# Kernel optimization log

Hardware: AMD Instinct MI355X
Metric: run time of the kernel (lower is better)

## Reference

```python
"""Hybrid bidirectional encoder trunk: DEPTH layers of [half-step SwiGLU FFN] -> [parallel gated merge of three token mixers: bidirectional HGRN2 recurrence, gated short conv, 2-D neighbourhood attention] -> [half-step SwiGLU FFN], then a final RMSNorm.
The same parameters are applied to two request groups:
  x_prompt (BATCH, SEQ, D_MODEL)         -> y_prompt (BATCH, SEQ, D_MODEL)
  x_sample (DEC_BATCH, DEC_SEQ, D_MODEL) -> y_sample (DEC_BATCH, DEC_SEQ, D_MODEL)
Tokens form a grid with row = t // GRID_W, column = t % GRID_W.
"""
import jax, jax.numpy as jnp
from jax import lax
import numpy as np

D_MODEL = 1024
BATCH = 16
SEQ = 2048
DEPTH = 4
DEC_BATCH = 8
DEC_SEQ = 4096

GRID_W = 64
RMS_EPS = 1e-6
F_FLOOR = 1e-30
MASK_VALUE = -1e30
D_FF = 2816
HG_HEADS = 4
HG_DK = 128
HG_DV = 128
HG_KWIDTH = HG_HEADS * HG_DK
HG_WIDTH = HG_HEADS * HG_DV
HG_CHUNK = 64
CV_GROUPS = 4
CV_GROUP_DIM = 128
CV_WIDTH = CV_GROUPS * CV_GROUP_DIM
CONV_K = 3
NA_HEADS = 8
NA_DH = 64
NA_WIDTH = NA_HEADS * NA_DH
NA_KH = 8
NA_KW = 16
NA_QB = 16
NA_NQB = GRID_W // NA_QB
NA_KBW = NA_QB + NA_KW
NA_SCALE = NA_DH ** -0.5
IN_WIDTHS = (HG_KWIDTH, HG_WIDTH, HG_KWIDTH, HG_KWIDTH, HG_WIDTH,
             CV_WIDTH, CV_WIDTH, CV_WIDTH,
             NA_WIDTH, NA_WIDTH, NA_WIDTH,
             D_MODEL, D_MODEL, D_MODEL)
N_IN = sum(IN_WIDTHS)


def rmsnorm(x, gain):
    x32 = x.astype(jnp.float32)
    y = x32 * lax.rsqrt(jnp.mean(x32 * x32, axis=-1, keepdims=True) + RMS_EPS)
    return (y * gain.astype(jnp.float32)).astype(x.dtype)


def swiglu_ffn(x, norm_g, w_gu, w_down):
    h = rmsnorm(x, norm_g) @ w_gu
    a, b = jnp.split(h, 2, axis=-1)
    return (jax.nn.silu(a) * b) @ w_down


def hgrn2_lower_bounds(lb_logits):
    p = jax.nn.softmax(lb_logits.astype(jnp.float32), axis=1)
    return jnp.cumsum(p, axis=1) - p[:, :1]


def hgrn2_gates(z, lb):
    z32 = z.astype(jnp.float32)
    f = lb + (1.0 - lb) * jax.nn.sigmoid(z32)
    logf = jnp.log(jnp.maximum(f, F_FLOOR))
    k = (1.0 - lb) * jax.nn.sigmoid(-z32)
    return k, logf


def hgrn2_chunk_scan(q, k, v, logf):
    B, T, H, DK = q.shape
    DV = v.shape[-1]
    C = HG_CHUNK
    N = T // C

    def to_chunks(a):
        return a.reshape(B, N, C, H, a.shape[-1]).transpose(1, 0, 3, 2, 4)

    tri = jnp.asarray(np.tril(np.ones((C, C), dtype=bool)))[:, :, None]

    def step(S, inp):
        qc, kc, vc, lc = inp
        b = jnp.cumsum(lc, axis=2)
        o_inter = jnp.einsum('bhtk,bhkv->bhtv', qc * jnp.exp(b), S)
        diff = b[:, :, :, None, :] - b[:, :, None, :, :]
        decay = jnp.where(tri, jnp.exp(jnp.where(tri, diff, 0.0)), 0.0)
        A = jnp.einsum('bhtk,bhtsk->bhts', qc, decay * kc[:, :, None, :, :])
        o_intra = jnp.einsum('bhts,bhsv->bhtv', A, vc)
        b_end = b[:, :, -1, :]
        S = jnp.exp(b_end)[..., None] * S + jnp.einsum(
            'bhsk,bhsv->bhkv', kc * jnp.exp(b_end[:, :, None, :] - b), vc)
        return S, o_inter + o_intra

    S0 = jnp.zeros((B, H, DK, DV), jnp.float32)
    _, o = lax.scan(step, S0, (to_chunks(q), to_chunks(k), to_chunks(v), to_chunks(logf)))
    return o.transpose(1, 0, 3, 2, 4).reshape(B, T, H, DV)


def neighbourhood_attention(q, k, v, rpb):
    B, T, H, dh = q.shape
    rows = T // GRID_W
    kh = min(NA_KH, rows)
    qg = q.reshape(B, rows, NA_NQB, NA_QB, H, dh).transpose(1, 0, 2, 3, 4, 5)
    kg = k.reshape(B, rows, GRID_W, H, dh)
    vg = v.reshape(B, rows, GRID_W, H, dh)
    qcol = np.arange(GRID_W).reshape(NA_NQB, NA_QB)
    kstart = np.clip(np.arange(NA_NQB) * NA_QB - NA_KW // 2, 0, GRID_W - NA_KBW)
    kcol = kstart[:, None] + np.arange(NA_KBW)
    cs = np.clip(qcol - NA_KW // 2, 0, GRID_W - NA_KW)
    col_ok = jnp.asarray((kcol[:, None, :] >= cs[..., None]) & (kcol[:, None, :] < cs[..., None] + NA_KW))
    dc = np.clip(kcol[:, None, :] - qcol[..., None] + NA_KW - 1, 0, 2 * NA_KW - 2)
    rpb_col = rpb.astype(jnp.float32)[:, :, dc]

    def one_row(args):
        r, q_row = args
        rs = jnp.clip(r - kh // 2, 0, rows - kh)
        k_win = lax.dynamic_slice_in_dim(kg, rs, kh, axis=1)[:, :, kcol]
        v_win = lax.dynamic_slice_in_dim(vg, rs, kh, axis=1)[:, :, kcol]
        s = jnp.einsum('bjqhd,bajkhd->bhjqak', q_row, k_win).astype(jnp.float32) * NA_SCALE
        dr = rs + jnp.arange(kh) - r + NA_KH - 1
        bias = jnp.take(rpb_col, dr, axis=1).transpose(0, 2, 3, 1, 4)
        s = jnp.where(col_ok[:, :, None, :], s + bias, MASK_VALUE)
        p = jax.nn.softmax(s, axis=(-2, -1))
        o = jnp.einsum('bhjqak,bajkhd->bjqhd', p.astype(v_win.dtype), v_win)
        return o.reshape(B, GRID_W, H * dh)

    out = lax.map(one_row, (jnp.arange(rows), qg))
    return out.transpose(1, 0, 2, 3).reshape(B, T, H * dh)


def hybrid_mixer(u, layer_lb, w_in, hg_out_norm, w_hg_out, conv_w, conv_b, w_cv_out,
                 na_rpb, w_na_out, w_out):
    B, T, _ = u.shape
    proj = u @ w_in
    splits = np.cumsum(IN_WIDTHS)[:-1].tolist()
    (hq, hi, hzf, hzb, hg, ca, cb, cc, nq, nk, nv, g_hg, g_cv, g_na) = jnp.split(proj, splits, axis=-1)

    q = hq.reshape(B, T, HG_HEADS, HG_DK).astype(jnp.float32)
    v = hi.reshape(B, T, HG_HEADS, HG_DV).astype(jnp.float32)
    k_f, logf_f = hgrn2_gates(hzf.reshape(B, T, HG_HEADS, HG_DK), layer_lb[0].reshape(HG_HEADS, HG_DK))
    k_b, logf_b = hgrn2_gates(hzb.reshape(B, T, HG_HEADS, HG_DK), layer_lb[1].reshape(HG_HEADS, HG_DK))
    flip = lambda a: jnp.flip(a, axis=1)
    o = hgrn2_chunk_scan(q, k_f, v, logf_f) + flip(hgrn2_chunk_scan(flip(q), flip(k_b), flip(v), flip(logf_b)))
    o = o * lax.rsqrt(jnp.mean(o * o, axis=-1, keepdims=True) + RMS_EPS) \
        * hg_out_norm.astype(jnp.float32).reshape(HG_HEADS, HG_DV)
    o = o.reshape(B, T, HG_WIDTH) * jax.nn.silu(hg.astype(jnp.float32))
    y_hg = o.astype(u.dtype) @ w_hg_out

    z = cc * ca
    zc = lax.conv_general_dilated(z, conv_w[:, None, :].astype(z.dtype), window_strides=(1,),
                                  padding=((CONV_K // 2, CONV_K // 2),),
                                  dimension_numbers=('NWC', 'WIO', 'NWC'),
                                  feature_group_count=CV_WIDTH)
    y_cv = (cb * (zc + conv_b)) @ w_cv_out

    o_na = neighbourhood_attention(nq.reshape(B, T, NA_HEADS, NA_DH), nk.reshape(B, T, NA_HEADS, NA_DH),
                                   nv.reshape(B, T, NA_HEADS, NA_DH), na_rpb)
    y_na = o_na @ w_na_out

    m = jax.nn.sigmoid(g_hg) * y_hg + jax.nn.sigmoid(g_cv) * y_cv + jax.nn.sigmoid(g_na) * y_na
    return m @ w_out


def run_trunk(x, ffn1_norm, ffn1_w_gu, ffn1_w_down, mix_norm, w_in, hg_lb_logits, hg_out_norm,
              w_hg_out, conv_w, conv_b, w_cv_out, na_rpb, w_na_out, w_out,
              ffn2_norm, ffn2_w_gu, ffn2_w_down, final_norm):
    lb_all = hgrn2_lower_bounds(hg_lb_logits)
    for l in range(DEPTH):
        x = x + 0.5 * swiglu_ffn(x, ffn1_norm[l], ffn1_w_gu[l], ffn1_w_down[l])
        x = x + hybrid_mixer(rmsnorm(x, mix_norm[l]), lb_all[:, l], w_in[l], hg_out_norm[l], w_hg_out[l],
                             conv_w[l], conv_b[l], w_cv_out[l], na_rpb[l], w_na_out[l], w_out[l])
        x = x + 0.5 * swiglu_ffn(x, ffn2_norm[l], ffn2_w_gu[l], ffn2_w_down[l])
    return rmsnorm(x, final_norm)


def setup_inputs(seed: int = 0) -> dict:
    key = jax.random.key(seed)
    ks = jax.random.split(key, 24)
    nrm = lambda k, shape, scale: jax.random.normal(k, shape, jnp.float32) * scale
    L, D = DEPTH, D_MODEL
    return {
        'x_prompt': nrm(ks[0], (BATCH, SEQ, D), 1.0),
        'x_sample': nrm(ks[1], (DEC_BATCH, DEC_SEQ, D), 1.0),
        'ffn1_norm': 1.0 + nrm(ks[2], (L, D), 0.02),
        'ffn1_w_gu': nrm(ks[3], (L, D, 2 * D_FF), D ** -0.5),
        'ffn1_w_down': nrm(ks[4], (L, D_FF, D), D_FF ** -0.5),
        'mix_norm': 1.0 + nrm(ks[5], (L, D), 0.02),
        'w_in': nrm(ks[6], (L, D, N_IN), D ** -0.5),
        'hg_lb_logits': 1.0 + nrm(ks[7], (2, L, HG_KWIDTH), 0.1),
        'hg_out_norm': 1.0 + nrm(ks[8], (L, HG_WIDTH), 0.02),
        'w_hg_out': nrm(ks[9], (L, HG_WIDTH, D), HG_WIDTH ** -0.5),
        'conv_w': nrm(ks[10], (L, CONV_K, CV_WIDTH), CONV_K ** -0.5),
        'conv_b': nrm(ks[11], (L, CV_WIDTH), 0.01),
        'w_cv_out': nrm(ks[12], (L, CV_WIDTH, D), CV_WIDTH ** -0.5),
        'na_rpb': nrm(ks[13], (L, NA_HEADS, 2 * NA_KH - 1, 2 * NA_KW - 1), 0.1),
        'w_na_out': nrm(ks[14], (L, NA_WIDTH, D), NA_WIDTH ** -0.5),
        'w_out': nrm(ks[15], (L, D, D), D ** -0.5),
        'ffn2_norm': 1.0 + nrm(ks[16], (L, D), 0.02),
        'ffn2_w_gu': nrm(ks[17], (L, D, 2 * D_FF), D ** -0.5),
        'ffn2_w_down': nrm(ks[18], (L, D_FF, D), D_FF ** -0.5),
        'final_norm': 1.0 + nrm(ks[19], (D,), 0.02),
    }


def reference(x_prompt, x_sample, ffn1_norm, ffn1_w_gu, ffn1_w_down, mix_norm, w_in, hg_lb_logits,
              hg_out_norm, w_hg_out, conv_w, conv_b, w_cv_out, na_rpb, w_na_out, w_out,
              ffn2_norm, ffn2_w_gu, ffn2_w_down, final_norm):
    y_prompt = run_trunk(x_prompt, ffn1_norm, ffn1_w_gu, ffn1_w_down, mix_norm, w_in, hg_lb_logits,
                         hg_out_norm, w_hg_out, conv_w, conv_b, w_cv_out, na_rpb, w_na_out, w_out,
                         ffn2_norm, ffn2_w_gu, ffn2_w_down, final_norm)
    y_sample = run_trunk(x_sample, ffn1_norm, ffn1_w_gu, ffn1_w_down, mix_norm, w_in, hg_lb_logits,
                         hg_out_norm, w_hg_out, conv_w, conv_b, w_cv_out, na_rpb, w_na_out, w_out,
                         ffn2_norm, ffn2_w_gu, ffn2_w_down, final_norm)
    return (y_prompt, y_sample)
```

## Files before the change

### kernel.hip

```cpp
#include <hip/hip_runtime.h>
#include <hip/hip_cooperative_groups.h>
#include <cstdio>
#include <cstdint>
namespace cg = cooperative_groups;
#ifndef ONE_LAUNCH
#define ONE_LAUNCH 1
#endif
#ifndef REP_HG
#define REP_HG 1
#endif
#ifndef REP_NA
#define REP_NA 1
#endif
#ifndef REP_SYNC
#define REP_SYNC 1
#endif
#ifndef REP_GEMM
#define REP_GEMM 1
#endif
#ifndef REP_M3
#define REP_M3 1
#endif
namespace pg8 {
#define PG8_LAS __attribute__((address_space(3)))
typedef unsigned short bf16_t;
typedef short bf16x8 __attribute__((ext_vector_type(8)));
typedef float f32x4 __attribute__((ext_vector_type(4)));
typedef unsigned u32x4 __attribute__((ext_vector_type(4)));
constexpr int BM = 256, BK = 64, HALF = 128, HTB = HALF * BK * 2  , STAGE_BYTES = 8 * HTB, NXCD = 8, WGM = 8;

__host__ __device__ __forceinline__ int lds_byte(int r, int c) { const int st = (r >> 4) * 2 + (c >> 5), rr = r & 15, cc = c & 31, ob = rr * 64 + cc * 2; return st * 1024 + (ob ^ (((ob >> 9) & 1) << 5)); }
__host__ __device__ __forceinline__ void stage_rc(int b, int& R, int& C) { const int st = b / 1024, sb = b % 1024, swz = sb ^ (((sb >> 9) & 1) << 5); R = (st >> 1) * 16 + swz / 64; C = (st & 1) * 32 + (swz % 64) / 2; }
__host__ __device__ __forceinline__ int perm32(int rho) { const int n = rho >> 4, i = rho & 15; return 8 * (i >> 2) + 4 * n + (i & 3); }

struct Unit { int pm, pn; };
struct Gemm { const bf16_t* A; const bf16_t* Bt; int M, N, K; };

struct StaticOrder {
    int nM, nN, nwg, G, c;
    __host__ __device__ void init(int M, int N, int G_, int c_) { nM = M / BM; nN = N / BM; nwg = nM * nN; G = G_; c = c_; }
    __host__ __device__ bool next(int i, Unit& u) const {
        const long L = (long)i * G + c; if (L >= nwg) return false;
        int wgid = (int)L; { const int q = nwg / NXCD, r = nwg % NXCD, xcd = wgid % NXCD, off = wgid / NXCD; wgid = (xcd < r ? xcd * (q + 1) : r * (q + 1) + (xcd - r) * q) + off; }
        const int nig = WGM * nN, gid = wgid / nig, fm = gid * WGM, gsz = (nM - fm) < WGM ? (nM - fm) : WGM;
        u.pm = fm + ((wgid % nig) % gsz); u.pn = (wgid % nig) / gsz; return true;
    }
    __device__ __forceinline__ void a_ready(const Unit&) const {}
    __device__ __forceinline__ void done(const Unit&) const {}
};

__device__ __forceinline__ unsigned cvt_pk_bf16(float lo, float hi) { unsigned r; asm volatile("v_cvt_pk_bf16_f32 %0, %1, %2" : "=v"(r) : "v"(lo), "v"(hi)); return r; }
__device__ __forceinline__ float row_rs(const float* ssq, int row) {
    const f32x4* p = (const f32x4*)(ssq + (size_t)row * 16);
    const f32x4 a = p[0], b = p[1], c = p[2], d = p[3];
    const float s = (((a[0] + a[1]) + (a[2] + a[3])) + ((b[0] + b[1]) + (b[2] + b[3]))) + (((c[0] + c[1]) + (c[2] + c[3])) + ((d[0] + d[1]) + (d[2] + d[3])));
    return __builtin_amdgcn_rsqf(s * (1.0f / 1024.0f) + 1e-6f);
}
__device__ __forceinline__ float sigm(float v) { return __builtin_amdgcn_rcpf(1.0f + __expf(-v)); }

struct EpiSwiGLU {
    static constexpr bool PERM = true, AFTER_DRAIN = false;
    bf16_t* H; const float* ssq;
    __device__ __forceinline__ void operator()(const f32x4 (&acc)[2][2][4][2], const Unit& u, int wr, int wc, int fr, int fq) const {
        const int row0 = u.pm * BM + wr * 64 + fr, col0 = u.pn * 128 + wc * 32 + 8 * fq;
#pragma unroll
        for (int ai = 0; ai < 2; ++ai)
#pragma unroll
            for (int m = 0; m < 4; ++m) {
                const int row = row0 + ai * HALF + m * 16; const float rs = row_rs(ssq, row);
                u32x4 w;
#pragma unroll
                for (int n = 0; n < 2; ++n) {
                    const f32x4 a = acc[ai][0][m][n] * rs, b = acc[ai][1][m][n] * rs; f32x4 h;
#pragma unroll
                    for (int e = 0; e < 4; ++e) h[e] = a[e] * sigm(a[e]) * b[e];
                    w[2 * n] = cvt_pk_bf16(h[0], h[1]); w[2 * n + 1] = cvt_pk_bf16(h[2], h[3]);
                }
                *(u32x4*)(H + (size_t)row * 2816 + col0) = w;
                asm volatile("" ::: "memory");
            }
    }
};
struct EpiRes {
    static constexpr bool PERM = true, AFTER_DRAIN = false;
    float* X; bf16_t* XB; float* ssq; float alpha;
    __device__ __forceinline__ void operator()(const f32x4 (&acc)[2][2][4][2], const Unit& u, int wr, int wc, int fr, int fq) const {
        const int row0 = u.pm * BM + wr * 64 + fr, col0 = u.pn * BM + wc * 32 + 8 * fq;
#pragma unroll
        for (int ai = 0; ai < 2; ++ai)
#pragma unroll
            for (int m = 0; m < 4; ++m) {
                const int row = row0 + ai * HALF + m * 16; float ss = 0.f;
#pragma unroll
                for (int bj = 0; bj < 2; ++bj) {
                    float* xp = X + (size_t)row * 1024 + col0 + bj * HALF;
                    f32x4 x0 = *(const f32x4*)xp, x1 = *(const f32x4*)(xp + 4);
                    x0 = x0 + acc[ai][bj][m][0] * alpha; x1 = x1 + acc[ai][bj][m][1] * alpha;
                    *(f32x4*)xp = x0; *(f32x4*)(xp + 4) = x1;
                    u32x4 w; w.x = cvt_pk_bf16(x0[0], x0[1]); w.y = cvt_pk_bf16(x0[2], x0[3]); w.z = cvt_pk_bf16(x1[0], x1[1]); w.w = cvt_pk_bf16(x1[2], x1[3]);
                    *(u32x4*)(XB + (size_t)row * 1024 + col0 + bj * HALF) = w;
                    ss += ((x0[0] * x0[0] + x0[1] * x0[1]) + (x0[2] * x0[2] + x0[3] * x0[3])) + ((x1[0] * x1[0] + x1[1] * x1[1]) + (x1[2] * x1[2] + x1[3] * x1[3]));
                }
                ss += __shfl_xor(ss, 16); ss += __shfl_xor(ss, 32);
                if (fq == 0) ssq[(size_t)row * 16 + u.pn * 4 + wc] = ss;
                asm volatile("" ::: "memory");
            }
    }
};
struct EpiProj {
    static constexpr bool PERM = true, AFTER_DRAIN = false;
    bf16_t* PA; bf16_t* PG; const float* ssq;
    __device__ __forceinline__ void operator()(const f32x4 (&acc)[2][2][4][2], const Unit& u, int wr, int wc, int fr, int fq) const {
        const int row0 = u.pm * BM + wr * 64 + fr;
        bf16_t* base; int ld, colt;
        if (u.pn < 22) { base = PA; ld = 5632; colt = u.pn * BM; } else { base = PG; ld = 3072; colt = (u.pn - 22) * BM; }
        const int col0 = colt + wc * 32 + 8 * fq;
#pragma unroll
        for (int ai = 0; ai < 2; ++ai)
#pragma unroll
            for (int m = 0; m < 4; ++m) {
                const int row = row0 + ai * HALF + m * 16; const float rs = row_rs(ssq, row);
#pragma unroll
                for (int bj = 0; bj < 2; ++bj) {
                    const f32x4 v0 = acc[ai][bj][m][0] * rs, v1 = acc[ai][bj][m][1] * rs;
                    u32x4 w; w.x = cvt_pk_bf16(v0[0], v0[1]); w.y = cvt_pk_bf16(v0[2], v0[3]); w.z = cvt_pk_bf16(v1[0], v1[1]); w.w = cvt_pk_bf16(v1[2], v1[3]);
                    *(u32x4*)(base + (size_t)row * ld + col0 + bj * HALF) = w;
                }
                asm volatile("" ::: "memory");
            }
    }
};
template <int I> struct EpiMerge {
    static constexpr bool PERM = true, AFTER_DRAIN = false;
    const bf16_t* PG; float* MF; bf16_t* MB;
    __device__ __forceinline__ void operator()(const f32x4 (&acc)[2][2][4][2], const Unit& u, int wr, int wc, int fr, int fq) const {
        const int row0 = u.pm * BM + wr * 64 + fr, col0 = u.pn * BM + wc * 32 + 8 * fq;
#pragma unroll
        for (int ai = 0; ai < 2; ++ai)
#pragma unroll
            for (int m = 0; m < 4; ++m) {
                const int row = row0 + ai * HALF + m * 16;
#pragma unroll
                for (int bj = 0; bj < 2; ++bj) {
                    const int col = col0 + bj * HALF;
                    const u32x4 gw = *(const u32x4*)(PG + (size_t)row * 3072 + I * 1024 + col);
                    f32x4 g0, g1;
                    g0[0] = __uint_as_float(gw.x << 16); g0[1] = __uint_as_float(gw.x & 0xffff0000u); g0[2] = __uint_as_float(gw.y << 16); g0[3] = __uint_as_float(gw.y & 0xffff0000u);
                    g1[0] = __uint_as_float(gw.z << 16); g1[1] = __uint_as_float(gw.z & 0xffff0000u); g1[2] = __uint_as_float(gw.w << 16); g1[3] = __uint_as_float(gw.w & 0xffff0000u);
                    f32x4 t0, t1;
#pragma unroll
                    for (int e = 0; e < 4; ++e) { t0[e] = sigm(g0[e]) * acc[ai][bj][m][0][e]; t1[e] = sigm(g1[e]) * acc[ai][bj][m][1][e]; }
                    float* mp = MF + (size_t)row * 1024 + col;
                    if (I > 0) { t0 = t0 + *(const f32x4*)mp; t1 = t1 + *(const f32x4*)(mp + 4); }
                    if (I < 2) { *(f32x4*)mp = t0; *(f32x4*)(mp + 4) = t1; }
                    else { u32x4 w; w.x = cvt_pk_bf16(t0[0], t0[1]); w.y = cvt_pk_bf16(t0[2], t0[3]); w.z = cvt_pk_bf16(t1[0], t1[1]); w.w = cvt_pk_bf16(t1[2], t1[3]);
                           *(u32x4*)(MB + (size_t)row * 1024 + col) = w; }
                }
                asm volatile("" ::: "memory");
            }
    }
};
template <class Epi, class Sched, bool ALIGN_EPI = false, bool SP2 = false>
__device__ __forceinline__ void gemm_phase(PG8_LAS unsigned char* lds, const Gemm g, const Sched& S, const Epi& E) {
    int tid = threadIdx.x; asm volatile("" : "+v"(tid));
    const int wid = __builtin_amdgcn_readfirstlane(tid >> 6), lane = tid & 63, wr = wid >> 2, wc = wid & 3, fr = lane & 15, fq = lane >> 4;
    const int K = g.K, nt = K / BK;
    unsigned voffA[2], voffB[2];
#pragma unroll
    for (int i = 0; i < 2; ++i) { int R, C; stage_rc(tid * 16 + i * 8192, R, C); const int Rb = Epi::PERM ? ((R & ~31) + perm32(R & 31)) : R;
        voffA[i] = (unsigned)(R * K + C) * 2u; voffB[i] = (unsigned)(Rb * K + C) * 2u; }
    const size_t kstep = (size_t)(BK * 2);
    const size_t hstep = (size_t)HALF * K * 2;
    const size_t tstep = 2 * hstep;
    const unsigned ldsw = (unsigned)wid * 1024u;
    const int aoff = lds_byte(wr * 64 + fr, fq * 8), boff = lds_byte(wc * 32 + fr, fq * 8);
#define PG8_SA(b, h) (((b) * 2 + (h)) * HTB)
#define PG8_SB(b, h) ((4 + (b) * 2 + (h)) * HTB)
#define PG8_STAGE(bufoff, gbase, voff) do { _Pragma("unroll") for (int _i = 0; _i < 2; ++_i) \
        __builtin_amdgcn_global_load_lds((const unsigned*)((const char*)(gbase) + (voff)[_i]), (PG8_LAS unsigned*)(lds + (bufoff) + ldsw + _i * 8192), 16, 0, 0); } while (0)
#define PG8_LDA(dst, b, h) do { _Pragma("unroll") for (int m = 0; m < 4; ++m) _Pragma("unroll") for (int k = 0; k < 2; ++k) dst[m][k] = *(const PG8_LAS bf16x8*)(lds + PG8_SA(b, h) + aoff + m * 2048 + k * 1024); } while (0)
#define PG8_LDB(dst, b, h) do { _Pragma("unroll") for (int n = 0; n < 2; ++n) _Pragma("unroll") for (int k = 0; k < 2; ++k) dst[n][k] = *(const PG8_LAS bf16x8*)(lds + PG8_SB(b, h) + boff + n * 2048 + k * 1024); } while (0)
#define PG8_MMA(ai, bj, At, Bt) do { __builtin_amdgcn_s_setprio(1); _Pragma("unroll") for (int m = 0; m < 4; ++m) _Pragma("unroll") for (int n = 0; n < 2; ++n) _Pragma("unroll") for (int k = 0; k < 2; ++k) \
        acc[ai][bj][m][n] = __builtin_amdgcn_mfma_f32_16x16x32_bf16(Bt[n][k], At[m][k], acc[ai][bj][m][n], 0, 0, 0); __builtin_amdgcn_s_setprio(0); } while (0)
#define PG8_WAIT_V(n) asm volatile("s_waitcnt vmcnt(" #n ")" ::: "memory")
#define PG8_WAIT_L(n) asm volatile("s_waitcnt lgkmcnt(" #n ")" ::: "memory")
#define PG8_BAR __builtin_amdgcn_s_barrier()
#define PG8_SCHED __builtin_amdgcn_sched_barrier(0)
    Unit cur, nxt; int ui = 0;
    if (!S.next(0, cur)) return;
    f32x4 acc[2][2][4][2];
#pragma unroll
    for (int a = 0; a < 2; ++a)
#pragma unroll
        for (int b = 0; b < 2; ++b)
#pragma unroll
            for (int m = 0; m < 4; ++m)
#pragma unroll
                for (int n = 0; n < 2; ++n) acc[a][b][m][n] = (f32x4){0.f, 0.f, 0.f, 0.f};
    bf16x8 At[4][2], B0[2][2], B1[2][2];
    const char* cA = (const char*)g.A + (size_t)cur.pm * tstep; const char* cB = (const char*)g.Bt + (size_t)cur.pn * tstep;
    S.a_ready(cur);
    if constexpr (SP2) {
        PG8_STAGE(PG8_SB(0, 0), cB, voffB); PG8_STAGE(PG8_SB(0, 1), cB + hstep, voffB); PG8_STAGE(PG8_SA(0, 0), cA, voffA); PG8_STAGE(PG8_SA(0, 1), cA + hstep, voffA);
        if (wr == 1) PG8_BAR;
        PG8_WAIT_V(2); PG8_BAR;
        PG8_STAGE(PG8_SB(1, 0), cB + kstep, voffB); PG8_STAGE(PG8_SA(1, 0), cA + kstep, voffA); PG8_STAGE(PG8_SB(1, 1), cB + hstep + kstep, voffB);
        PG8_WAIT_V(6); PG8_BAR;
    } else {
        PG8_STAGE(PG8_SB(0, 0), cB, voffB); PG8_STAGE(PG8_SA(0, 0), cA, voffA); PG8_STAGE(PG8_SB(0, 1), cB + hstep, voffB); PG8_STAGE(PG8_SA(0, 1), cA + hstep, voffA);
        if (wr == 1) PG8_BAR;
        PG8_WAIT_V(4); PG8_BAR;
        PG8_STAGE(PG8_SB(1, 0), cB + kstep, voffB); PG8_STAGE(PG8_SA(1, 0), cA + kstep, voffA); PG8_STAGE(PG8_SB(1, 1), cB + hstep + kstep, voffB);
        PG8_WAIT_V(6); PG8_BAR;
    }
    for (;;) {
        const bool has_next = S.next(ui + 1, nxt);
        const char* nA = has_next ? (const char*)g.A + (size_t)nxt.pm * tstep : cA; const char* nB = has_next ? (const char*)g.Bt + (size_t)nxt.pn * tstep : cB;
        for (int t = 0; t < nt; t += 2) {
            const bool last = (t == nt - 2);
            const char* a1 = cA + (size_t)(t + 1) * kstep;
            const char* a2 = last ? nA : cA + (size_t)(t + 2) * kstep; const char* b2 = last ? nB : cB + (size_t)(t + 2) * kstep;
            const char* a3 = a2 + kstep; const char* b3 = b2 + kstep;
            if (last && has_next) S.a_ready(nxt);
            if constexpr (SP2) {
            PG8_LDB(B0, 0, 0); PG8_LDB(B1, 0, 1); PG8_SCHED; PG8_LDA(At, 0, 0); PG8_STAGE(PG8_SA(1, 1), a1 + hstep, voffA);
            PG8_WAIT_V(8); PG8_WAIT_L(0); PG8_BAR; PG8_MMA(0, 0, At, B0); PG8_MMA(0, 1, At, B1); PG8_BAR; PG8_SCHED;
            PG8_LDA(At, 0, 1); PG8_STAGE(PG8_SB(0, 0), b2, voffB); PG8_STAGE(PG8_SB(0, 1), b2 + hstep, voffB); PG8_STAGE(PG8_SA(0, 0), a2, voffA);
            PG8_WAIT_V(8); PG8_WAIT_L(0); PG8_BAR; PG8_MMA(1, 0, At, B0); PG8_MMA(1, 1, At, B1); PG8_BAR; PG8_SCHED;
            PG8_LDB(B0, 1, 0); PG8_LDB(B1, 1, 1); PG8_SCHED; PG8_LDA(At, 1, 0); PG8_STAGE(PG8_SA(0, 1), a2 + hstep, voffA);
            PG8_WAIT_V(8); PG8_WAIT_L(0); PG8_BAR; PG8_MMA(0, 0, At, B0); PG8_MMA(0, 1, At, B1); PG8_BAR; PG8_SCHED;
            PG8_LDA(At, 1, 1); PG8_STAGE(PG8_SB(1, 0), b3, voffB); PG8_STAGE(PG8_SB(1, 1), b3 + hstep, voffB); PG8_STAGE(PG8_SA(1, 0), a3, voffA);
            PG8_WAIT_V(8); PG8_WAIT_L(0); PG8_BAR; PG8_MMA(1, 0, At, B0); PG8_MMA(1, 1, At, B1); PG8_BAR; PG8_SCHED;
            } else {
            PG8_LDB(B0, 0, 0); PG8_SCHED; PG8_LDA(At, 0, 0); PG8_STAGE(PG8_SA(1, 1), a1 + hstep, voffA);
            PG8_WAIT_L(8); PG8_BAR; PG8_WAIT_L(0); PG8_MMA(0, 0, At, B0); PG8_BAR; PG8_SCHED;
            PG8_LDB(B1, 0, 1); PG8_STAGE(PG8_SB(0, 0), b2, voffB);
            PG8_BAR; PG8_WAIT_L(0); PG8_MMA(0, 1, At, B1); PG8_BAR;
            PG8_LDA(At, 0, 1); PG8_STAGE(PG8_SA(0, 0), a2, voffA);
            PG8_BAR; PG8_WAIT_L(0); PG8_MMA(1, 0, At, B0); PG8_BAR; PG8_SCHED;
            PG8_STAGE(PG8_SB(0, 1), b2 + hstep, voffB);
            PG8_WAIT_V(6); PG8_BAR; PG8_MMA(1, 1, At, B1); PG8_BAR;
            PG8_LDB(B0, 1, 0); PG8_SCHED; PG8_LDA(At, 1, 0); PG8_STAGE(PG8_SA(0, 1), a2 + hstep, voffA);
            PG8_WAIT_L(8); PG8_BAR; PG8_WAIT_L(0); PG8_MMA(0, 0, At, B0); PG8_BAR; PG8_SCHED;
            PG8_LDB(B1, 1, 1); PG8_STAGE(PG8_SB(1, 0), b3, voffB);
            PG8_BAR; PG8_WAIT_L(0); PG8_MMA(0, 1, At, B1); PG8_BAR;
            PG8_LDA(At, 1, 1); PG8_STAGE(PG8_SA(1, 0), a3, voffA);
            PG8_BAR; PG8_WAIT_L(0); PG8_MMA(1, 0, At, B0); PG8_BAR; PG8_SCHED;
            PG8_STAGE(PG8_SB(1, 1), b3 + hstep, voffB);
            PG8_WAIT_V(6); PG8_BAR; PG8_MMA(1, 1, At, B1); PG8_BAR;
            }
        }
        if constexpr (ALIGN_EPI) { if (wr == 0) PG8_BAR; }
        if constexpr (!Epi::AFTER_DRAIN) { E(acc, cur, wr, wc, fr, fq); S.done(cur); }
        if (!has_next) break;
#pragma unroll
        for (int a = 0; a < 2; ++a)
#pragma unroll
            for (int b = 0; b < 2; ++b)
#pragma unroll
                for (int m = 0; m < 4; ++m)
#pragma unroll
                    for (int n = 0; n < 2; ++n) acc[a][b][m][n] = (f32x4){0.f, 0.f, 0.f, 0.f};
        cur = nxt; cA = nA; cB = nB; ++ui;
        if constexpr (ALIGN_EPI) { if (wr == 1) PG8_BAR; }
    }
    PG8_WAIT_V(0);
    if constexpr (!ALIGN_EPI) { if (wr == 0) PG8_BAR; }
    PG8_BAR;
    if constexpr (Epi::AFTER_DRAIN) { E.fused(acc, cur, wr, wc, fr, fq, lds, wid, lane); S.done(cur); }
#undef PG8_SA
#undef PG8_SB
#undef PG8_STAGE
#undef PG8_LDA
#undef PG8_LDB
#undef PG8_MMA
#undef PG8_WAIT_V
#undef PG8_WAIT_L
#undef PG8_BAR
#undef PG8_SCHED
}
}
#define LAS __attribute__((address_space(3)))
typedef unsigned short bf16;
typedef unsigned v4u __attribute__((ext_vector_type(4)));
typedef unsigned v2u __attribute__((ext_vector_type(2)));
using pg8::f32x4; using pg8::bf16x8; using pg8::cvt_pk_bf16;

constexpr int D = 1024, FF = 2816, NLAYER = 4, TG = 16384, NGROUP = 4, NTHR = 512, NWAVES = 8;
constexpr int PA_LD = 5632, PG_LD = 3072;
constexpr int C_HQ = 0, C_HI = 512, C_HZF = 1024, C_HZB = 1536, C_HG = 2048, C_CA = 2560, C_CB = 3072, C_CC = 3584, C_NQ = 4096, C_NK = 4608, C_NV = 5120;
constexpr size_t MiB = 1u << 20;
constexpr size_t WS_CTL = 0, CTL_BYTES = 1 * MiB, WS_W = 1 * MiB, WS_XB = 221 * MiB, WS_SSQ = 253 * MiB, WS_PA = 254 * MiB, WS_PG = 430 * MiB, WS_O3 = 526 * MiB, WS_OD = 574 * MiB, WS_END = 638 * MiB;
constexpr size_t OFF_GU1 = 0, OFF_D1 = 5767168, OFF_IN = 8650752, OFF_HG = 17563648, OFF_CV = 18087936, OFF_NA = 18612224, OFF_OUT = 19136512, OFF_GU2 = 20185088, OFF_D2 = 25952256, LAYER_EL = 28835840;
constexpr int LDS_BYTES = 147456, LDS_MISC = 147456 - 64;
constexpr int CW_BAR = 4096;

__device__ __forceinline__ unsigned f2bf(float f) { unsigned u = __float_as_uint(f); return (u + 0x7fffu + ((u >> 16) & 1u)) >> 16; }
__device__ __forceinline__ float bf2f(unsigned b) { return __uint_as_float(b << 16); }
__device__ __forceinline__ float bflo(unsigned w) { return __uint_as_float(w << 16); }
__device__ __forceinline__ float bfhi(unsigned w) { return __uint_as_float(w & 0xffff0000u); }
__device__ __forceinline__ float sigm(float v) { return __builtin_amdgcn_rcpf(1.0f + __expf(-v)); }
__device__ __forceinline__ float wave_sum(float v) {
#pragma unroll
    for (int o = 1; o < 64; o <<= 1) v += __shfl_xor(v, o);
    return v;
}

__device__ __forceinline__ void cvt_item(const float* W, int K, int N, bf16* WT, const float* gain, bool permgu, LAS float* scr, int item, int lane) {
    const int nblk = N / 32, kb = item / nblk, nb = item % nblk, k0 = 64 * kb, n0 = 32 * nb;
#pragma unroll 8
    for (int i = 0; i < 32; ++i) { const int kk = 2 * i + (lane >> 5); const float g = gain ? gain[k0 + kk] : 1.0f; scr[kk * 33 + (lane & 31)] = W[(size_t)(k0 + kk) * N + n0 + (lane & 31)] * g; }
    asm volatile("s_waitcnt lgkmcnt(0)" ::: "memory");
    int dn0 = n0;
    if (permgu) { const int half = n0 >= FF ? 1 : 0; const int j = n0 - half * FF; dn0 = (j >> 7) * 256 + half * 128 + (j & 127); }
    const int c = lane & 7;
#pragma unroll
    for (int j = 0; j < 4; ++j) { const int n = (lane >> 3) + 8 * j; const LAS float* s = scr + (8 * c) * 33 + n;
        v4u o; o.x = cvt_pk_bf16(s[0 * 33], s[1 * 33]); o.y = cvt_pk_bf16(s[2 * 33], s[3 * 33]); o.z = cvt_pk_bf16(s[4 * 33], s[5 * 33]); o.w = cvt_pk_bf16(s[6 * 33], s[7 * 33]);
        *(v4u*)(WT + (size_t)(dn0 + n) * K + k0 + 8 * c) = o; }
    asm volatile("s_waitcnt lgkmcnt(0)" ::: "memory");
}

template <int K> __device__ __forceinline__ f32x4 mma_lds(f32x4 acc, const LAS bf16* A, int pa, const LAS bf16* B, int pb, int lane) {
    const int r = lane & 15, q = lane >> 4;
#pragma unroll
    for (int ks = 0; ks < K / 32; ++ks) {
        const bf16x8 a = *(const LAS bf16x8*)(A + r * pa + ks * 32 + q * 8);
        const bf16x8 b = *(const LAS bf16x8*)(B + r * pb + ks * 32 + q * 8);
        acc = __builtin_amdgcn_mfma_f32_16x16x32_bf16(a, b, acc, 0, 0, 0);
    }
    return acc;
}

constexpr int H_QT = 0, H_KT = 17408, H_KTT = 34816, H_VT = 53248, H_ST = 57856, H_AM = 66560, H_SEG = 75776, H_ER = 77824, H_EE = 78336;
__device__ __forceinline__ void hgrn2_item(LAS unsigned char* lds, const bf16* PA, float* OD, const float* lb_logits, int layer, int item, int T, int tid) {
    const int lane = tid & 63, wave = __builtin_amdgcn_readfirstlane(tid >> 6), c16 = lane & 15, quad = lane >> 4;
    const int vs = item & 3, dir = (item >> 2) & 1, h = (item >> 3) & 3, seq = item >> 5;
    const int base = seq * T;
    const int k = tid & 127, tq = tid >> 7;
    LAS bf16* QT = (LAS bf16*)(lds + H_QT); LAS bf16* KT = (LAS bf16*)(lds + H_KT); LAS bf16* KTT = (LAS bf16*)(lds + H_KTT);
    LAS bf16* VT = (LAS bf16*)(lds + H_VT); LAS bf16* STt = (LAS bf16*)(lds + H_ST); LAS bf16* AM = (LAS bf16*)(lds + H_AM);
    LAS float* SEG = (LAS float*)(lds + H_SEG); LAS float* ER = (LAS float*)(lds + H_ER); LAS float* EE = (LAS float*)(lds + H_EE);
    float lb;
    { float lg[4], mx = -3e38f;
#pragma unroll
      for (int l = 0; l < 4; ++l) { lg[l] = lb_logits[(dir * 4 + l) * 512 + h * 128 + k]; mx = fmaxf(mx, lg[l]); }
      float tot = 0.f, num = 0.f;
#pragma unroll
      for (int l = 0; l < 4; ++l) { const float e = __expf(lg[l] - mx); tot += e; if (l >= 1 && l <= layer) num += e; }
      lb = num / tot; }
    const float oml = 1.0f - lb;
    const int nchunk = T / 64;
    const bf16* zsrc = PA + (dir ? C_HZB : C_HZF) + h * 128 + k;
    const bf16* qsrc = PA + C_HQ + h * 128 + k;
    const bf16* vsrc = PA + C_HI + h * 128 + vs * 32 + (tid & 3) * 8;
    float* odst = OD + (size_t)dir * TG * 512 + h * 128 + vs * 32;
    unsigned short zr[16], qr[16]; v4u vr = {0u, 0u, 0u, 0u};
#define HG_ROW(tau) (base + (dir ? (T - 1 - (tau)) : (tau)))
#define HG_LOAD(c) do { _Pragma("unroll") for (int i = 0; i < 16; ++i) { const size_t ro = (size_t)HG_ROW((c) * 64 + 16 * tq + i) * PA_LD; zr[i] = zsrc[ro]; qr[i] = qsrc[ro]; } \
        if (tid < 256) vr = *(const v4u*)(vsrc + (size_t)HG_ROW((c) * 64 + (tid >> 2)) * PA_LD); } while (0)
    HG_LOAD(0);
    f32x4 accS[2]; accS[0] = (f32x4){0.f, 0.f, 0.f, 0.f}; accS[1] = accS[0];
    for (int c = 0; c < nchunk; ++c) {
        float b[16], kv[16]; float cum = 0.f;
#pragma unroll
        for (int i = 0; i < 16; ++i) { const float zf = bf2f(zr[i]); const float sg = sigm(zf); const float f = lb + oml * sg; cum += __logf(fmaxf(f, 1e-30f)); b[i] = cum; kv[i] = oml * (1.0f - sg); }
        SEG[tq * 128 + k] = cum;
        __syncthreads();
        const float s0 = SEG[k], s1 = SEG[128 + k], s2 = SEG[256 + k], s3 = SEG[384 + k];
        const float pre = tq == 0 ? 0.f : (tq == 1 ? s0 : (tq == 2 ? s0 + s1 : (s0 + s1) + s2));
        const float r = s0 + s1, bend = (s0 + s1) + (s2 + s3);
        unsigned kpk[8];
#pragma unroll
        for (int i = 0; i < 16; ++i) {
            const float bt = pre + b[i];
            const float eq = __expf(fminf(bt - r, 80.f)), ek = __expf(fminf(r - bt, 80.f));
            const unsigned qb = f2bf(bf2f(qr[i]) * eq), kb = f2bf(kv[i] * ek);
            const int tau = 16 * tq + i;
            QT[tau * 136 + k] = (bf16)qb; KT[tau * 136 + k] = (bf16)kb;
            if (i & 1) kpk[i >> 1] |= kb << 16; else kpk[i >> 1] = kb;
        }
        *(LAS v4u*)(KTT + k * 72 + 16 * tq) = (v4u){kpk[0], kpk[1], kpk[2], kpk[3]};
        *(LAS v4u*)(KTT + k * 72 + 16 * tq + 8) = (v4u){kpk[4], kpk[5], kpk[6], kpk[7]};
        if (tq == 0) { ER[k] = __expf(r); EE[k] = __expf(bend - r); }
        if (tid < 256) { const int s = tid >> 2, vq = tid & 3;
            VT[(vq * 8 + 0) * 72 + s] = (bf16)(vr.x & 0xffffu); VT[(vq * 8 + 1) * 72 + s] = (bf16)(vr.x >> 16);
            VT[(vq * 8 + 2) * 72 + s] = (bf16)(vr.y & 0xffffu); VT[(vq * 8 + 3) * 72 + s] = (bf16)(vr.y >> 16);
            VT[(vq * 8 + 4) * 72 + s] = (bf16)(vr.z & 0xffffu); VT[(vq * 8 + 5) * 72 + s] = (bf16)(vr.z >> 16);
            VT[(vq * 8 + 6) * 72 + s] = (bf16)(vr.w & 0xffffu); VT[(vq * 8 + 7) * 72 + s] = (bf16)(vr.w >> 16); }
        __syncthreads();
        if (c + 1 < nchunk) HG_LOAD(c + 1);
#pragma unroll
        for (int e = 0; e < 2; ++e) { const int id = wave * 2 + e, tt = id >> 2, st = id & 3;
            f32x4 a = (f32x4){0.f, 0.f, 0.f, 0.f};
            if (st <= tt) a = mma_lds<128>(a, QT + tt * 16 * 136, 136, KT + st * 16 * 136, 136, lane);
#pragma unroll
            for (int i = 0; i < 4; ++i) { const int t = tt * 16 + quad * 4 + i, s = st * 16 + c16; const float val = (st <= tt && s <= t) ? a[i] : 0.f; AM[t * 72 + s] = (bf16)f2bf(val); } }
        { const f32x4 erv = *(const LAS f32x4*)(ER + wave * 16 + quad * 4);
#pragma unroll
          for (int e = 0; e < 2; ++e) { const f32x4 sp = accS[e] * erv; v2u w; w.x = cvt_pk_bf16(sp[0], sp[1]); w.y = cvt_pk_bf16(sp[2], sp[3]);
              *(LAS v2u*)(STt + (e * 16 + c16) * 136 + wave * 16 + quad * 4) = w; } }
        __syncthreads();
        { const int tt = wave & 3, vt = wave >> 2; f32x4 o = (f32x4){0.f, 0.f, 0.f, 0.f};
          o = mma_lds<128>(o, QT + tt * 16 * 136, 136, STt + vt * 16 * 136, 136, lane);
          o = mma_lds<64>(o, AM + tt * 16 * 72, 72, VT + vt * 16 * 72, 72, lane);
#pragma unroll
          for (int i = 0; i < 4; ++i) { const int tau = c * 64 + tt * 16 + quad * 4 + i; odst[(size_t)HG_ROW(tau) * 512 + vt * 16 + c16] = o[i]; } }
        { const f32x4 erv = *(const LAS f32x4*)(ER + wave * 16 + quad * 4); const f32x4 eev = *(const LAS f32x4*)(EE + wave * 16 + quad * 4);
#pragma unroll
          for (int e = 0; e < 2; ++e) { f32x4 sp = accS[e] * erv; sp = mma_lds<64>(sp, KTT + wave * 16 * 72, 72, VT + e * 16 * 72, 72, lane); accS[e] = sp * eev; } }
    }
    __syncthreads();
#undef HG_ROW
#undef HG_LOAD
}

__device__ __forceinline__ void na_item(LAS unsigned char* lds, const bf16* PA, const float* rpb, bf16* ONA, int item, int T, int tid) {
    const int lane = tid & 63, h = __builtin_amdgcn_readfirstlane(tid >> 6), c16 = lane & 15, quad = lane >> 4;
    const int ips = T / 16, seq = item / ips, rem = item % ips, r = rem >> 2, j = rem & 3;
    const int rows = T / 64, rs = min(max(r - 4, 0), rows - 8), kstart = (j == 0) ? 0 : (j == 1) ? 8 : (j == 2) ? 24 : 32;
    const int base = seq * T, qtok = base + r * 64 + 16 * j + c16;
    const bf16* qp = PA + (size_t)qtok * PA_LD + C_NQ + h * 64 + quad * 8;
    const bf16x8 Qb0 = *(const bf16x8*)qp, Qb1 = *(const bf16x8*)(qp + 32);
    const int qcol = 16 * j + c16, cs = min(max(qcol - 8, 0), 48);
    const float* rp = rpb + h * 465;
    f32x4 sacc[16]; float mx = -3e38f;
#pragma unroll
    for (int a = 0; a < 8; ++a)
#pragma unroll
        for (int hh = 0; hh < 2; ++hh) {
            const int ktok = base + (rs + a) * 64 + kstart + hh * 16 + c16;
            const bf16* kp = PA + (size_t)ktok * PA_LD + C_NK + h * 64 + quad * 8;
            const bf16x8 Ka0 = *(const bf16x8*)kp, Ka1 = *(const bf16x8*)(kp + 32);
            f32x4 s = (f32x4){0.f, 0.f, 0.f, 0.f};
            s = __builtin_amdgcn_mfma_f32_16x16x32_bf16(Ka0, Qb0, s, 0, 0, 0);
            s = __builtin_amdgcn_mfma_f32_16x16x32_bf16(Ka1, Qb1, s, 0, 0, 0);
            const int dr = rs + a - r + 7;
#pragma unroll
            for (int i = 0; i < 4; ++i) { const int kcol = kstart + hh * 16 + quad * 4 + i; const bool ok = (kcol >= cs) && (kcol < cs + 16); const int dc = min(max(kcol - qcol + 15, 0), 30);
                const float val = ok ? s[i] * 0.125f + rp[dr * 31 + dc] : -1e30f; s[i] = val; mx = fmaxf(mx, val); }
            sacc[a * 2 + hh] = s;
        }
    mx = fmaxf(mx, __shfl_xor(mx, 16)); mx = fmaxf(mx, __shfl_xor(mx, 32));
    float sum = 0.f;
#pragma unroll
    for (int t = 0; t < 16; ++t)
#pragma unroll
        for (int i = 0; i < 4; ++i) { const float p = __expf(sacc[t][i] - mx); sacc[t][i] = p; sum += p; }
    sum += __shfl_xor(sum, 16); sum += __shfl_xor(sum, 32);
    bf16x8 pb[8];
#pragma unroll
    for (int a = 0; a < 8; ++a) { v4u w; w.x = cvt_pk_bf16(sacc[2 * a][0], sacc[2 * a][1]); w.y = cvt_pk_bf16(sacc[2 * a][2], sacc[2 * a][3]);
        w.z = cvt_pk_bf16(sacc[2 * a + 1][0], sacc[2 * a + 1][1]); w.w = cvt_pk_bf16(sacc[2 * a + 1][2], sacc[2 * a + 1][3]); pb[a] = __builtin_bit_cast(bf16x8, w); }
    LAS bf16* VT = (LAS bf16*)(lds + h * 17408);
    f32x4 oacc[4];
#pragma unroll
    for (int dt = 0; dt < 4; ++dt) oacc[dt] = (f32x4){0.f, 0.f, 0.f, 0.f};
#pragma unroll
    for (int half = 0; half < 2; ++half) {
        __syncthreads();
#pragma unroll 4
        for (int it = 0; it < 16; ++it) { const int idx = it * 64 + lane, key = idx >> 3, dg = idx & 7, al = key >> 5, kc = key & 31;
            const int tok = base + (rs + half * 4 + al) * 64 + kstart + kc;
            const v4u vec = *(const v4u*)(PA + (size_t)tok * PA_LD + C_NV + h * 64 + dg * 8);
            LAS bf16* vp = VT + (dg * 8) * 136 + key;
            vp[0 * 136] = (bf16)(vec.x & 0xffffu); vp[1 * 136] = (bf16)(vec.x >> 16); vp[2 * 136] = (bf16)(vec.y & 0xffffu); vp[3 * 136] = (bf16)(vec.y >> 16);
            vp[4 * 136] = (bf16)(vec.z & 0xffffu); vp[5 * 136] = (bf16)(vec.z >> 16); vp[6 * 136] = (bf16)(vec.w & 0xffffu); vp[7 * 136] = (bf16)(vec.w >> 16); }
        __syncthreads();
#pragma unroll
        for (int al = 0; al < 4; ++al)
#pragma unroll
            for (int dt = 0; dt < 4; ++dt) { const LAS bf16* p = VT + (dt * 16 + c16) * 136 + al * 32 + quad * 4;
                const v2u lo = *(const LAS v2u*)p, hi = *(const LAS v2u*)(p + 16);
                const bf16x8 af = __builtin_bit_cast(bf16x8, (v4u){lo.x, lo.y, hi.x, hi.y});
                oacc[dt] = __builtin_amdgcn_mfma_f32_16x16x32_bf16(af, pb[half * 4 + al], oacc[dt], 0, 0, 0); }
    }
    const float inv = __builtin_amdgcn_rcpf(sum);
#pragma unroll
    for (int dt = 0; dt < 4; ++dt) { const f32x4 o = oacc[dt] * inv; v2u w; w.x = cvt_pk_bf16(o[0], o[1]); w.y = cvt_pk_bf16(o[2], o[3]);
        *(v2u*)(ONA + (size_t)qtok * 512 + h * 64 + dt * 16 + quad * 4) = w; }
}

#define XB_TMO      128
#define XB_XCNT(j)  (256  + 64 * (j))
#define XB_XSUB(j)  (1280 + 64 * (j))
#define XB_XGEN(j)  (2304 + 64 * (j))
#define XB_TOP      3328
#define XB_TOPGEN   3392
#define XCD_BAR_WORDS 3456
#define XB_SPIN_CAP (1u << 18)

__device__ __forceinline__ unsigned xb_ld(unsigned* p)              { return __hip_atomic_load(p, __ATOMIC_RELAXED, __HIP_MEMORY_SCOPE_AGENT); }
__device__ __forceinline__ unsigned xb_add(unsigned* p, unsigned v) { return __hip_atomic_fetch_add(p, v, __ATOMIC_RELAXED, __HIP_MEMORY_SCOPE_AGENT); }
__device__ __forceinline__ unsigned xb_xcc_id() { return (unsigned)__builtin_amdgcn_s_getreg((3 << 11) | 20) & 0xFu; }
#define XB_SPIN(cond, bar) do { unsigned _sp = 0; while (cond) { __builtin_amdgcn_s_sleep(1); \
    if ((++_sp & 255u) == 0u) { if (xb_ld(&(bar)[XB_TMO])) break; if (_sp > XB_SPIN_CAP) { atomicAdd(&(bar)[XB_TMO], 1u); break; } } } } while (0)

struct XcdBarrier {
    unsigned* bar; unsigned x;
    volatile LAS unsigned* st;
};

__device__ __forceinline__ XcdBarrier xcd_barrier_post(unsigned* bar, volatile LAS unsigned* st) {
    XcdBarrier b; b.bar = bar; b.x = xb_xcc_id(); b.st = st;
    if (threadIdx.x == 0) (void)xb_add(&bar[XB_XCNT(b.x)], 1u);
    return b;
}
__device__ __forceinline__ void xcd_barrier_complete(unsigned* bar, unsigned x, unsigned& nloc, unsigned& nx) {
    const unsigned G = gridDim.x * gridDim.y * gridDim.z;
    unsigned sum, cnt, mine, sp = 0u;
    for (;;) {
        sum = 0u; cnt = 0u; mine = 0u;
#pragma unroll
        for (unsigned j = 0; j < 16; ++j) { const unsigned c = xb_ld(&bar[XB_XCNT(j)]); sum += c; cnt += (c > 0u) ? 1u : 0u; mine = (j == x) ? c : mine; }
        if (sum == G) break;
        __builtin_amdgcn_s_sleep(1);
        if ((++sp & 255u) == 0u) { if (xb_ld(&bar[XB_TMO])) break; if (sp > XB_SPIN_CAP) { atomicAdd(&bar[XB_TMO], 1u); break; } }
    }
    nloc = mine > 0u ? mine : 1u; nx = cnt > 0u ? cnt : 1u;
}

__device__ __forceinline__ void xcd_barrier(const XcdBarrier& b) {
    asm volatile("s_waitcnt vmcnt(0)" ::: "memory");
    __syncthreads();
    if (threadIdx.x == 0) {
        unsigned* bar = b.bar;
        __builtin_amdgcn_s_waitcnt(0);
        unsigned nloc = b.st[0], nx = b.st[1];
        if (nloc == 0u) { xcd_barrier_complete(bar, b.x, nloc, nx); b.st[0] = nloc; b.st[1] = nx; }
        const unsigned old = xb_add(&bar[XB_XSUB(b.x)], 1u);
        const unsigned gen = old / nloc;
        if (old + 1u == (gen + 1u) * nloc) {
            __builtin_amdgcn_fence(__ATOMIC_RELEASE, "agent");
            asm volatile("s_waitcnt vmcnt(0)" ::: "memory");
            const unsigned og = xb_add(&bar[XB_TOP], 1u);
            const unsigned tg = og / nx;
            if (og + 1u == (tg + 1u) * nx) xb_add(&bar[XB_TOPGEN], 1u);
            else XB_SPIN(xb_ld(&bar[XB_TOPGEN]) == tg, bar);
            __builtin_amdgcn_fence(__ATOMIC_ACQUIRE, "agent");
            xb_add(&bar[XB_XGEN(b.x)], 1u);
            asm volatile("s_waitcnt vmcnt(0)" ::: "memory");
        } else {
            XB_SPIN(xb_ld(&bar[XB_XGEN(b.x)]) == gen, bar);
            __builtin_amdgcn_fence(__ATOMIC_ACQUIRE, "agent");
            asm volatile("s_waitcnt vmcnt(0)" ::: "memory");
        }
    }
    __syncthreads();
}
struct Args { const float* in[20]; float* out; unsigned char* ws; int ph_lo, ph_hi; };
enum { K_CVT = 0, K_G0, K_UP, K_RES, K_M1, K_M2, K_M3, K_M4, K_GF };

__global__ void __launch_bounds__(NTHR, 2) mk_fwd(Args args) {
    extern __shared__ __attribute__((aligned(16))) unsigned char lds_raw[];
    LAS unsigned char* lds = (LAS unsigned char*)lds_raw;
    cg::grid_group grid = cg::this_grid();
    const int hi = args.ph_hi;
    { volatile LAS unsigned* st0 = (volatile LAS unsigned*)(lds + LDS_MISC + 32); if (threadIdx.x < 2) st0[threadIdx.x] = 0u; __syncthreads(); }
    XcdBarrier xbar = xcd_barrier_post((unsigned*)(args.ws + WS_CTL) + CW_BAR, (volatile LAS unsigned*)(lds + LDS_MISC + 32));
    for (int ph = args.ph_lo; ph < hi; ++ph) {
        int bid = blockIdx.x, G = gridDim.x; asm volatile("" : "+s"(bid), "+s"(G));
        int tid = threadIdx.x; asm volatile("" : "+v"(tid));
        const int lane = tid & 63, wave = __builtin_amdgcn_readfirstlane(tid >> 6);
        const int gw = bid * NWAVES + wave, NGW = G * NWAVES;
        int kind, g = 0, l = 0, s = 0;
        if (ph == 0) kind = K_CVT;
        else { const int q = ph - 1; g = q / 38; const int r = q % 38;
            if (r == 0) kind = K_G0; else if (r == 37) kind = K_GF;
            else { l = (r - 1) / 9; s = (r - 1) % 9; kind = (s == 0 || s == 7) ? K_UP : (s == 1 || s == 8 || s == 6) ? K_RES : (s == 2) ? K_M1 : (s == 3) ? K_M2 : (s == 4) ? K_M3 : K_M4; } }
        unsigned char* ws = args.ws;
        bf16* XB = (bf16*)(ws + WS_XB); float* SSQ = (float*)(ws + WS_SSQ);
        bf16* PA = (bf16*)(ws + WS_PA); bf16* PG = (bf16*)(ws + WS_PG);
        bf16* OHG = (bf16*)(ws + WS_O3); bf16* OCV = OHG + (size_t)TG * 512; bf16* ONA = OCV + (size_t)TG * 512;
        float* OD = (float*)(ws + WS_OD);
        const bf16* Wl = (const bf16*)(ws + WS_W) + (size_t)l * LAYER_EL;
        const int T = g < 2 ? 2048 : 4096;
        float* X = args.out + (size_t)g * TG * D;

        if (kind == K_CVT) {
            LAS float* scr = (LAS float*)(lds + wave * 16384);
            constexpr int I_GU = 16 * 176, I_DN = 44 * 32, I_IN = 16 * 272, I_MX = 8 * 32, I_OUT = 16 * 32;
            constexpr int I_LAYER = 2 * I_GU + 2 * I_DN + I_IN + 3 * I_MX + I_OUT;
            for (int it = gw; it < NLAYER * I_LAYER; it += NGW) {
                const int ll = it / I_LAYER; int r = it % I_LAYER; bf16* Wd = (bf16*)(ws + WS_W) + (size_t)ll * LAYER_EL;
                const float* src; const float* gain = nullptr; int K, N; size_t off; bool perm = false;
                if (r < I_GU) { src = args.in[3] + (size_t)ll * D * 2 * FF; K = D; N = 2 * FF; off = OFF_GU1; gain = args.in[2] + ll * D; perm = true; }
                else if ((r -= I_GU) < I_DN) { src = args.in[4] + (size_t)ll * FF * D; K = FF; N = D; off = OFF_D1; }
                else if ((r -= I_DN) < I_IN) { src = args.in[6] + (size_t)ll * D * 8704; K = D; N = 8704; off = OFF_IN; gain = args.in[5] + ll * D; }
                else if ((r -= I_IN) < I_MX) { src = args.in[9] + (size_t)ll * 512 * D; K = 512; N = D; off = OFF_HG; }
                else if ((r -= I_MX) < I_MX) { src = args.in[12] + (size_t)ll * 512 * D; K = 512; N = D; off = OFF_CV; }
                else if ((r -= I_MX) < I_MX) { src = args.in[14] + (size_t)ll * 512 * D; K = 512; N = D; off = OFF_NA; }
                else if ((r -= I_MX) < I_OUT) { src = args.in[15] + (size_t)ll * D * D; K = D; N = D; off = OFF_OUT; }
                else if ((r -= I_OUT) < I_GU) { src = args.in[17] + (size_t)ll * D * 2 * FF; K = D; N = 2 * FF; off = OFF_GU2; gain = args.in[16] + ll * D; perm = true; }
                else { r -= I_GU; src = args.in[18] + (size_t)ll * FF * D; K = FF; N = D; off = OFF_D2; }
                cvt_item(src, K, N, Wd + off, gain, perm, scr, r, lane);
            }
        } else if (kind == K_G0) {
            const float* xin = (g < 2 ? args.in[0] : args.in[1]) + (size_t)(g & 1) * TG * D;
            for (int row = gw; row < TG; row += NGW) {
                const f32x4* xr = (const f32x4*)(xin + (size_t)row * D) + lane; f32x4* xo = (f32x4*)(X + (size_t)row * D) + lane; v2u* bo = (v2u*)(XB + (size_t)row * D) + lane;
                float ss = 0.f;
#pragma unroll
                for (int j = 0; j < 4; ++j) { const f32x4 v = xr[64 * j]; xo[64 * j] = v; v2u w; w.x = cvt_pk_bf16(v[0], v[1]); w.y = cvt_pk_bf16(v[2], v[3]); bo[64 * j] = w; ss += (v[0] * v[0] + v[1] * v[1]) + (v[2] * v[2] + v[3] * v[3]); }
                ss = wave_sum(ss);
                if (lane < 16) SSQ[(size_t)row * 16 + lane] = lane == 0 ? ss : 0.f;
            }
        } else if (kind == K_UP) {
            pg8::Gemm gm{XB, Wl + (s == 7 ? OFF_GU2 : OFF_GU1), TG, 2 * FF, D}; pg8::StaticOrder S; S.init(TG, 2 * FF, G, bid);
            pg8::EpiSwiGLU E{PA, SSQ};
#ifndef NO_UP
            for (int rep = 0; rep < REP_GEMM; ++rep) pg8::gemm_phase<pg8::EpiSwiGLU, pg8::StaticOrder, true, true>(lds, gm, S, E);
#endif
        } else if (kind == K_RES) {
            const int K = (s == 6) ? D : FF; const size_t off = (s == 6) ? OFF_OUT : (s == 1 ? OFF_D1 : OFF_D2);
            pg8::Gemm gm{PA, Wl + off, TG, D, K}; pg8::StaticOrder S; S.init(TG, D, G, bid);
            pg8::EpiRes E{X, XB, SSQ, (s == 6) ? 1.0f : 0.5f};
#ifndef NO_RES
            pg8::gemm_phase<pg8::EpiRes, pg8::StaticOrder, true, true>(lds, gm, S, E);
#endif
        } else if (kind == K_M1) {
            pg8::Gemm gm{XB, Wl + OFF_IN, TG, 8704, D}; pg8::StaticOrder S; S.init(TG, 8704, G, bid);
            pg8::EpiProj E{PA, PG, SSQ};
#ifndef NO_PROJ
            for (int rep = 0; rep < REP_GEMM; ++rep) pg8::gemm_phase<pg8::EpiProj, pg8::StaticOrder, true, true>(lds, gm, S, E);
#endif
        } else if (kind == K_M2) {
            const int nH = (TG / T) * 32;
#ifndef NO_HG
            for (int rep = 0; rep < REP_HG; ++rep) for (int it = bid; it < nH; it += G) hgrn2_item(lds, PA, OD, args.in[7], l, it, T, tid);
#endif
            LAS int* slot = (LAS int*)(lds + LDS_MISC);
            const float* rpb = args.in[13] + (size_t)l * 8 * 465;
            for (int rep = 0; rep < REP_NA; ++rep) {
            unsigned* cnt = (unsigned*)(ws + WS_CTL) + 64 * (1 + g * NLAYER + l) + 16 * rep;
            for (;;) {
                __syncthreads();
                if (tid == 0) *slot = (int)__hip_atomic_fetch_add(cnt, 1u, __ATOMIC_RELAXED, __HIP_MEMORY_SCOPE_AGENT);
                __syncthreads();
                const int it = *slot;
                if (it >= TG / 16) break;
#ifndef NO_NA
                na_item(lds, PA, rpb, ONA, it, T, tid);
#endif
            }
            }
        } else if (kind == K_M3) {
            const float* gno = args.in[8] + l * 512; const float* cw = args.in[10] + l * 3 * 512; const float* cbias = args.in[11] + l * 512;
            const int c0 = lane * 8;
            for (int rep = 0; rep < REP_M3; ++rep) for (int row = gw; row < TG; row += NGW) {
                const f32x4* pf = (const f32x4*)(OD + (size_t)row * 512 + c0); const f32x4* pbk = (const f32x4*)(OD + (size_t)TG * 512 + (size_t)row * 512 + c0);
                const f32x4 f0 = pf[0], f1 = pf[1], b0 = pbk[0], b1 = pbk[1];
                float o[8]; float ss = 0.f;
#pragma unroll
                for (int e = 0; e < 4; ++e) { o[e] = f0[e] + b0[e]; o[4 + e] = f1[e] + b1[e]; }
#pragma unroll
                for (int e = 0; e < 8; ++e) ss += o[e] * o[e];
                ss += __shfl_xor(ss, 1); ss += __shfl_xor(ss, 2); ss += __shfl_xor(ss, 4); ss += __shfl_xor(ss, 8);
                const float rs = __builtin_amdgcn_rsqf(ss * (1.0f / 128.0f) + 1e-6f);
                const bf16* prow = PA + (size_t)row * PA_LD;
                const v4u hgw = *(const v4u*)(prow + C_HG + c0);
                const float hgv[8] = {bflo(hgw.x), bfhi(hgw.x), bflo(hgw.y), bfhi(hgw.y), bflo(hgw.z), bfhi(hgw.z), bflo(hgw.w), bfhi(hgw.w)};
                const f32x4 gn0 = *(const f32x4*)(gno + c0), gn1 = *(const f32x4*)(gno + c0 + 4);
                const float gn[8] = {gn0[0], gn0[1], gn0[2], gn0[3], gn1[0], gn1[1], gn1[2], gn1[3]};
                float r8[8];
#pragma unroll
                for (int e = 0; e < 8; ++e) r8[e] = o[e] * rs * gn[e] * (hgv[e] * sigm(hgv[e]));
                v4u wo; wo.x = cvt_pk_bf16(r8[0], r8[1]); wo.y = cvt_pk_bf16(r8[2], r8[3]); wo.z = cvt_pk_bf16(r8[4], r8[5]); wo.w = cvt_pk_bf16(r8[6], r8[7]);
                *(v4u*)(OHG + (size_t)row * 512 + c0) = wo;
                const int tl = row & (T - 1);
                const v4u a1 = *(const v4u*)(prow + C_CA + c0), c1 = *(const v4u*)(prow + C_CC + c0), bb = *(const v4u*)(prow + C_CB + c0);
                v4u a0 = {0u, 0u, 0u, 0u}, cc0 = a0, a2 = a0, cc2 = a0;
                if (tl > 0) { a0 = *(const v4u*)(prow - PA_LD + C_CA + c0); cc0 = *(const v4u*)(prow - PA_LD + C_CC + c0); }
                if (tl < T - 1) { a2 = *(const v4u*)(prow + PA_LD + C_CA + c0); cc2 = *(const v4u*)(prow + PA_LD + C_CC + c0); }
                const float zm[8] = {bflo(a0.x) * bflo(cc0.x), bfhi(a0.x) * bfhi(cc0.x), bflo(a0.y) * bflo(cc0.y), bfhi(a0.y) * bfhi(cc0.y), bflo(a0.z) * bflo(cc0.z), bfhi(a0.z) * bfhi(cc0.z), bflo(a0.w) * bflo(cc0.w), bfhi(a0.w) * bfhi(cc0.w)};
                const float zc[8] = {bflo(a1.x) * bflo(c1.x), bfhi(a1.x) * bfhi(c1.x), bflo(a1.y) * bflo(c1.y), bfhi(a1.y) * bfhi(c1.y), bflo(a1.z) * bflo(c1.z), bfhi(a1.z) * bfhi(c1.z), bflo(a1.w) * bflo(c1.w), bfhi(a1.w) * bfhi(c1.w)};
                const float zp[8] = {bflo(a2.x) * bflo(cc2.x), bfhi(a2.x) * bfhi(cc2.x), bflo(a2.y) * bflo(cc2.y), bfhi(a2.y) * bfhi(cc2.y), bflo(a2.z) * bflo(cc2.z), bfhi(a2.z) * bfhi(cc2.z), bflo(a2.w) * bflo(cc2.w), bfhi(a2.w) * bfhi(cc2.w)};
                const float cbv[8] = {bflo(bb.x), bfhi(bb.x), bflo(bb.y), bfhi(bb.y), bflo(bb.z), bfhi(bb.z), bflo(bb.w), bfhi(bb.w)};
                const f32x4 w00 = *(const f32x4*)(cw + c0), w01 = *(const f32x4*)(cw + c0 + 4), w10 = *(const f32x4*)(cw + 512 + c0), w11 = *(const f32x4*)(cw + 512 + c0 + 4);
                const f32x4 w20 = *(const f32x4*)(cw + 1024 + c0), w21 = *(const f32x4*)(cw + 1024 + c0 + 4), bs0 = *(const f32x4*)(cbias + c0), bs1 = *(const f32x4*)(cbias + c0 + 4);
#pragma unroll
                for (int e = 0; e < 4; ++e) { r8[e] = cbv[e] * (w00[e] * zm[e] + w10[e] * zc[e] + w20[e] * zp[e] + bs0[e]); r8[4 + e] = cbv[4 + e] * (w01[e] * zm[4 + e] + w11[e] * zc[4 + e] + w21[e] * zp[4 + e] + bs1[e]); }
                wo.x = cvt_pk_bf16(r8[0], r8[1]); wo.y = cvt_pk_bf16(r8[2], r8[3]); wo.z = cvt_pk_bf16(r8[4], r8[5]); wo.w = cvt_pk_bf16(r8[6], r8[7]);
                *(v4u*)(OCV + (size_t)row * 512 + c0) = wo;
            }
        } else if (kind == K_M4) {
            pg8::StaticOrder S; S.init(TG, D, G, bid);
            { pg8::Gemm gm{OHG, Wl + OFF_HG, TG, D, 512}; pg8::EpiMerge<0> E{PG, OD, PA};
#ifndef NO_MERGE
            pg8::gemm_phase<pg8::EpiMerge<0>, pg8::StaticOrder, true, true>(lds, gm, S, E);
#endif
            }
            { pg8::Gemm gm{OCV, Wl + OFF_CV, TG, D, 512}; pg8::EpiMerge<1> E{PG, OD, PA};
#ifndef NO_MERGE
            pg8::gemm_phase<pg8::EpiMerge<1>, pg8::StaticOrder, true, true>(lds, gm, S, E);
#endif
            }
            { pg8::Gemm gm{ONA, Wl + OFF_NA, TG, D, 512}; pg8::EpiMerge<2> E{PG, OD, PA};
#ifndef NO_MERGE
            pg8::gemm_phase<pg8::EpiMerge<2>, pg8::StaticOrder, true, true>(lds, gm, S, E);
#endif
            }
        } else {
            const f32x4* fg = (const f32x4*)args.in[19] + lane;
            for (int row = gw; row < TG; row += NGW) {
                const float rs = pg8::row_rs(SSQ, row);
                f32x4* xo = (f32x4*)(X + (size_t)row * D) + lane;
#pragma unroll
                for (int j = 0; j < 4; ++j) xo[64 * j] = xo[64 * j] * fg[64 * j] * rs;
            }
        }
        if (ph + 1 < hi) { for (int rep = 0; rep < REP_SYNC; ++rep) { if (ph == 0) grid.sync(); else xcd_barrier(xbar); } }
    }
}
constexpr int N_PHASES = 1 + NGROUP * (1 + NLAYER * 9 + 1);

extern "C" void kernel_launch(void* const* d_in, const int* in_sizes, int n_in, void* d_out, int out_size, void* d_ws, size_t ws_size, hipStream_t stream) {
    static int grid = 0;
    if (grid == 0) {
        if (n_in != 20 || ws_size < WS_END) { fprintf(stderr, "kernel_launch: unexpected n_in %d / ws %zu\n", n_in, ws_size); grid = -1; return; }
        int dev = 0, cus = 0, per_cu = 0;
        hipGetDevice(&dev); hipDeviceGetAttribute(&cus, hipDeviceAttributeMultiprocessorCount, dev);
        hipFuncSetAttribute((const void*)mk_fwd, hipFuncAttributeMaxDynamicSharedMemorySize, LDS_BYTES);
        hipOccupancyMaxActiveBlocksPerMultiprocessor(&per_cu, (const void*)mk_fwd, NTHR, LDS_BYTES);
        if (per_cu < 1) per_cu = 1;
        grid = cus * per_cu;
        (void)hipGetLastError();
    }
    if (grid < 0) return;
    hipMemsetAsync((char*)d_ws + WS_CTL, 0, CTL_BYTES, stream);
    Args a{};
    for (int i = 0; i < 20; ++i) a.in[i] = (const float*)d_in[i];
    a.out = (float*)d_out; a.ws = (unsigned char*)d_ws;
#if ONE_LAUNCH
    a.ph_lo = 0; a.ph_hi = N_PHASES;
    void* kargs[] = {&a};
    hipError_t e = hipLaunchCooperativeKernel((const void*)mk_fwd, dim3(grid), dim3(NTHR), kargs, LDS_BYTES, stream);
    if (e != hipSuccess) fprintf(stderr, "cooperative launch failed: %s (grid %d)\n", hipGetErrorString(e), grid);
#else
    for (int p = 0; p < N_PHASES; ++p) { a.ph_lo = p; a.ph_hi = p + 1; hipLaunchKernelGGL(mk_fwd, dim3(grid), dim3(NTHR), LDS_BYTES, stream, a); }
#endif
}
```

Before: 22.99 ms.

## Keep residual stream and merge accumulator in bf16, retune HGRN2 and NA kernels

The fp32 residual copy X and fp32 merge accumulator are removed. Residual updates and the three-way gated merge now read and write only bf16 buffers, which cuts global memory traffic in the GEMM epilogues. The HGRN2 scan is templated on how many V tiles each item covers, so the two request groups use different work splits. Neighbourhood attention now prefetches V into registers, uses transposed LDS reads (ds_read_tr16) instead of scalar transposed stores, precomputes the mask and bias indices, and replaces the atomic work counter with a static XCD-aware item assignment. Keeping the residual in bf16 adds rounding error across layers, which may break numerical tolerance.

```diff
diff --git a/kernel.hip b/kernel.hip
--- a/kernel.hip
+++ b/kernel.hip
@@ -81,9 +81,13 @@
             }
     }
 };
+__device__ __forceinline__ void unpack8(const u32x4 w, f32x4& lo, f32x4& hi) {
+    lo[0] = __uint_as_float(w.x << 16); lo[1] = __uint_as_float(w.x & 0xffff0000u); lo[2] = __uint_as_float(w.y << 16); lo[3] = __uint_as_float(w.y & 0xffff0000u);
+    hi[0] = __uint_as_float(w.z << 16); hi[1] = __uint_as_float(w.z & 0xffff0000u); hi[2] = __uint_as_float(w.w << 16); hi[3] = __uint_as_float(w.w & 0xffff0000u);
+}
 struct EpiRes {
     static constexpr bool PERM = true, AFTER_DRAIN = false;
-    float* X; bf16_t* XB; float* ssq; float alpha;
+    bf16_t* XB; float* ssq; float alpha;
     __device__ __forceinline__ void operator()(const f32x4 (&acc)[2][2][4][2], const Unit& u, int wr, int wc, int fr, int fq) const {
         const int row0 = u.pm * BM + wr * 64 + fr, col0 = u.pn * BM + wc * 32 + 8 * fq;
 #pragma unroll
@@ -93,12 +97,11 @@
                 const int row = row0 + ai * HALF + m * 16; float ss = 0.f;
 #pragma unroll
                 for (int bj = 0; bj < 2; ++bj) {
-                    float* xp = X + (size_t)row * 1024 + col0 + bj * HALF;
-                    f32x4 x0 = *(const f32x4*)xp, x1 = *(const f32x4*)(xp + 4);
+                    bf16_t* xp = XB + (size_t)row * 1024 + col0 + bj * HALF;
+                    f32x4 x0, x1; unpack8(*(const u32x4*)xp, x0, x1);
                     x0 = x0 + acc[ai][bj][m][0] * alpha; x1 = x1 + acc[ai][bj][m][1] * alpha;
-                    *(f32x4*)xp = x0; *(f32x4*)(xp + 4) = x1;
                     u32x4 w; w.x = cvt_pk_bf16(x0[0], x0[1]); w.y = cvt_pk_bf16(x0[2], x0[3]); w.z = cvt_pk_bf16(x1[0], x1[1]); w.w = cvt_pk_bf16(x1[2], x1[3]);
-                    *(u32x4*)(XB + (size_t)row * 1024 + col0 + bj * HALF) = w;
+                    *(u32x4*)xp = w;
                     ss += ((x0[0] * x0[0] + x0[1] * x0[1]) + (x0[2] * x0[2] + x0[3] * x0[3])) + ((x1[0] * x1[0] + x1[1] * x1[1]) + (x1[2] * x1[2] + x1[3] * x1[3]));
                 }
                 ss += __shfl_xor(ss, 16); ss += __shfl_xor(ss, 32);
@@ -132,7 +135,7 @@
 };
 template <int I> struct EpiMerge {
     static constexpr bool PERM = true, AFTER_DRAIN = false;
-    const bf16_t* PG; float* MF; bf16_t* MB;
+    const bf16_t* PG; bf16_t* MB;
     __device__ __forceinline__ void operator()(const f32x4 (&acc)[2][2][4][2], const Unit& u, int wr, int wc, int fr, int fq) const {
         const int row0 = u.pm * BM + wr * 64 + fr, col0 = u.pn * BM + wc * 32 + 8 * fq;
 #pragma unroll
@@ -143,18 +146,14 @@
 #pragma unroll
                 for (int bj = 0; bj < 2; ++bj) {
                     const int col = col0 + bj * HALF;
-                    const u32x4 gw = *(const u32x4*)(PG + (size_t)row * 3072 + I * 1024 + col);
-                    f32x4 g0, g1;
-                    g0[0] = __uint_as_float(gw.x << 16); g0[1] = __uint_as_float(gw.x & 0xffff0000u); g0[2] = __uint_as_float(gw.y << 16); g0[3] = __uint_as_float(gw.y & 0xffff0000u);
-                    g1[0] = __uint_as_float(gw.z << 16); g1[1] = __uint_as_float(gw.z & 0xffff0000u); g1[2] = __uint_as_float(gw.w << 16); g1[3] = __uint_as_float(gw.w & 0xffff0000u);
+                    f32x4 g0, g1; unpack8(*(const u32x4*)(PG + (size_t)row * 3072 + I * 1024 + col), g0, g1);
                     f32x4 t0, t1;
 #pragma unroll
                     for (int e = 0; e < 4; ++e) { t0[e] = sigm(g0[e]) * acc[ai][bj][m][0][e]; t1[e] = sigm(g1[e]) * acc[ai][bj][m][1][e]; }
-                    float* mp = MF + (size_t)row * 1024 + col;
-                    if (I > 0) { t0 = t0 + *(const f32x4*)mp; t1 = t1 + *(const f32x4*)(mp + 4); }
-                    if (I < 2) { *(f32x4*)mp = t0; *(f32x4*)(mp + 4) = t1; }
-                    else { u32x4 w; w.x = cvt_pk_bf16(t0[0], t0[1]); w.y = cvt_pk_bf16(t0[2], t0[3]); w.z = cvt_pk_bf16(t1[0], t1[1]); w.w = cvt_pk_bf16(t1[2], t1[3]);
-                           *(u32x4*)(MB + (size_t)row * 1024 + col) = w; }
+                    bf16_t* mp = MB + (size_t)row * 1024 + col;
+                    if (I > 0) { f32x4 p0, p1; unpack8(*(const u32x4*)mp, p0, p1); t0 = t0 + p0; t1 = t1 + p1; }
+                    u32x4 w; w.x = cvt_pk_bf16(t0[0], t0[1]); w.y = cvt_pk_bf16(t0[2], t0[3]); w.z = cvt_pk_bf16(t1[0], t1[1]); w.w = cvt_pk_bf16(t1[2], t1[3]);
+                    *(u32x4*)mp = w;
                 }
                 asm volatile("" ::: "memory");
             }
@@ -284,6 +283,7 @@
 typedef unsigned short bf16;
 typedef unsigned v4u __attribute__((ext_vector_type(4)));
 typedef unsigned v2u __attribute__((ext_vector_type(2)));
+typedef short v4i16_t __attribute__((ext_vector_type(4)));
 using pg8::f32x4; using pg8::bf16x8; using pg8::cvt_pk_bf16;
 
 constexpr int D = 1024, FF = 2816, NLAYER = 4, TG = 16384, NGROUP = 4, NTHR = 512, NWAVES = 8;
@@ -333,9 +333,10 @@
 }
 
 constexpr int H_QT = 0, H_KT = 17408, H_KTT = 34816, H_VT = 53248, H_ST = 57856, H_AM = 66560, H_SEG = 75776, H_ER = 77824, H_EE = 78336;
-__device__ __forceinline__ void hgrn2_item(LAS unsigned char* lds, const bf16* PA, float* OD, const float* lb_logits, int layer, int item, int T, int tid) {
+template <int NVT> __device__ __forceinline__ void hgrn2_item(LAS unsigned char* lds, const bf16* PA, float* OD, const float* lb_logits, int layer, int item, int T, int tid) {
     const int lane = tid & 63, wave = __builtin_amdgcn_readfirstlane(tid >> 6), c16 = lane & 15, quad = lane >> 4;
-    const int vs = item & 3, dir = (item >> 2) & 1, h = (item >> 3) & 3, seq = item >> 5;
+    constexpr int NVS = 8 / NVT, VW = 16 * NVT, VTHR = 128 * NVT, VSH = (NVT == 2) ? 2 : 1;
+    const int vs = item % NVS, dir = (item / NVS) & 1, h = (item / (2 * NVS)) & 3, seq = item / (8 * NVS);
     const int base = seq * T;
     const int k = tid & 127, tq = tid >> 7;
     LAS bf16* QT = (LAS bf16*)(lds + H_QT); LAS bf16* KT = (LAS bf16*)(lds + H_KT); LAS bf16* KTT = (LAS bf16*)(lds + H_KTT);
@@ -353,14 +354,16 @@
     const int nchunk = T / 64;
     const bf16* zsrc = PA + (dir ? C_HZB : C_HZF) + h * 128 + k;
     const bf16* qsrc = PA + C_HQ + h * 128 + k;
-    const bf16* vsrc = PA + C_HI + h * 128 + vs * 32 + (tid & 3) * 8;
-    float* odst = OD + (size_t)dir * TG * 512 + h * 128 + vs * 32;
+    const bf16* vsrc = PA + C_HI + h * 128 + vs * VW + (tid & (VW / 8 - 1)) * 8;
+    float* odst = OD + (size_t)dir * TG * 512 + h * 128 + vs * VW;
     unsigned short zr[16], qr[16]; v4u vr = {0u, 0u, 0u, 0u};
 #define HG_ROW(tau) (base + (dir ? (T - 1 - (tau)) : (tau)))
 #define HG_LOAD(c) do { _Pragma("unroll") for (int i = 0; i < 16; ++i) { const size_t ro = (size_t)HG_ROW((c) * 64 + 16 * tq + i) * PA_LD; zr[i] = zsrc[ro]; qr[i] = qsrc[ro]; } \
-        if (tid < 256) vr = *(const v4u*)(vsrc + (size_t)HG_ROW((c) * 64 + (tid >> 2)) * PA_LD); } while (0)
+        if (tid < VTHR) vr = *(const v4u*)(vsrc + (size_t)HG_ROW((c) * 64 + (tid >> VSH)) * PA_LD); } while (0)
     HG_LOAD(0);
-    f32x4 accS[2]; accS[0] = (f32x4){0.f, 0.f, 0.f, 0.f}; accS[1] = accS[0];
+    f32x4 accS[NVT];
+#pragma unroll
+    for (int e = 0; e < NVT; ++e) accS[e] = (f32x4){0.f, 0.f, 0.f, 0.f};
     for (int c = 0; c < nchunk; ++c) {
         float b[16], kv[16]; float cum = 0.f;
 #pragma unroll
@@ -383,7 +386,7 @@
         *(LAS v4u*)(KTT + k * 72 + 16 * tq) = (v4u){kpk[0], kpk[1], kpk[2], kpk[3]};
         *(LAS v4u*)(KTT + k * 72 + 16 * tq + 8) = (v4u){kpk[4], kpk[5], kpk[6], kpk[7]};
         if (tq == 0) { ER[k] = __expf(r); EE[k] = __expf(bend - r); }
-        if (tid < 256) { const int s = tid >> 2, vq = tid & 3;
+        if (tid < VTHR) { const int s = tid >> VSH, vq = tid & (VW / 8 - 1);
             VT[(vq * 8 + 0) * 72 + s] = (bf16)(vr.x & 0xffffu); VT[(vq * 8 + 1) * 72 + s] = (bf16)(vr.x >> 16);
             VT[(vq * 8 + 2) * 72 + s] = (bf16)(vr.y & 0xffffu); VT[(vq * 8 + 3) * 72 + s] = (bf16)(vr.y >> 16);
             VT[(vq * 8 + 4) * 72 + s] = (bf16)(vr.z & 0xffffu); VT[(vq * 8 + 5) * 72 + s] = (bf16)(vr.z >> 16);
@@ -398,17 +401,17 @@
             for (int i = 0; i < 4; ++i) { const int t = tt * 16 + quad * 4 + i, s = st * 16 + c16; const float val = (st <= tt && s <= t) ? a[i] : 0.f; AM[t * 72 + s] = (bf16)f2bf(val); } }
         { const f32x4 erv = *(const LAS f32x4*)(ER + wave * 16 + quad * 4);
 #pragma unroll
-          for (int e = 0; e < 2; ++e) { const f32x4 sp = accS[e] * erv; v2u w; w.x = cvt_pk_bf16(sp[0], sp[1]); w.y = cvt_pk_bf16(sp[2], sp[3]);
+          for (int e = 0; e < NVT; ++e) { const f32x4 sp = accS[e] * erv; v2u w; w.x = cvt_pk_bf16(sp[0], sp[1]); w.y = cvt_pk_bf16(sp[2], sp[3]);
               *(LAS v2u*)(STt + (e * 16 + c16) * 136 + wave * 16 + quad * 4) = w; } }
         __syncthreads();
-        { const int tt = wave & 3, vt = wave >> 2; f32x4 o = (f32x4){0.f, 0.f, 0.f, 0.f};
+        if ((wave >> 2) < NVT) { const int tt = wave & 3, vt = wave >> 2; f32x4 o = (f32x4){0.f, 0.f, 0.f, 0.f};
           o = mma_lds<128>(o, QT + tt * 16 * 136, 136, STt + vt * 16 * 136, 136, lane);
           o = mma_lds<64>(o, AM + tt * 16 * 72, 72, VT + vt * 16 * 72, 72, lane);
 #pragma unroll
           for (int i = 0; i < 4; ++i) { const int tau = c * 64 + tt * 16 + quad * 4 + i; odst[(size_t)HG_ROW(tau) * 512 + vt * 16 + c16] = o[i]; } }
         { const f32x4 erv = *(const LAS f32x4*)(ER + wave * 16 + quad * 4); const f32x4 eev = *(const LAS f32x4*)(EE + wave * 16 + quad * 4);
 #pragma unroll
-          for (int e = 0; e < 2; ++e) { f32x4 sp = accS[e] * erv; sp = mma_lds<64>(sp, KTT + wave * 16 * 72, 72, VT + e * 16 * 72, 72, lane); accS[e] = sp * eev; } }
+          for (int e = 0; e < NVT; ++e) { f32x4 sp = accS[e] * erv; sp = mma_lds<64>(sp, KTT + wave * 16 * 72, 72, VT + e * 16 * 72, 72, lane); accS[e] = sp * eev; } }
     }
     __syncthreads();
 #undef HG_ROW
@@ -423,10 +426,18 @@
     const bf16* qp = PA + (size_t)qtok * PA_LD + C_NQ + h * 64 + quad * 8;
     const bf16x8 Qb0 = *(const bf16x8*)qp, Qb1 = *(const bf16x8*)(qp + 32);
     const int qcol = 16 * j + c16, cs = min(max(qcol - 8, 0), 48);
+    v4u vbuf[8];
+#define NA_VLOAD(qd) do { _Pragma("unroll") for (int it = 0; it < 8; ++it) { const int idx = it * 64 + lane, key = idx >> 3, dg = idx & 7; \
+        const int tok = base + (rs + 2 * (qd) + (key >> 5)) * 64 + kstart + (key & 31); vbuf[it] = *(const v4u*)(PA + (size_t)tok * PA_LD + C_NV + h * 64 + dg * 8); } } while (0)
+    NA_VLOAD(0);
     const float* rp = rpb + h * 465;
     f32x4 sacc[16]; float mx = -3e38f;
-#pragma unroll
-    for (int a = 0; a < 8; ++a)
+    int dcv[8]; bool okv[8];
+#pragma unroll
+    for (int e = 0; e < 8; ++e) { const int kcol = kstart + (e >> 2) * 16 + quad * 4 + (e & 3); okv[e] = (kcol >= cs) && (kcol < cs + 16); dcv[e] = min(max(kcol - qcol + 15, 0), 30); }
+#pragma unroll
+    for (int a = 0; a < 8; ++a) {
+        const float* rpa = rp + (rs + a - r + 7) * 31;
 #pragma unroll
         for (int hh = 0; hh < 2; ++hh) {
             const int ktok = base + (rs + a) * 64 + kstart + hh * 16 + c16;
@@ -435,12 +446,11 @@
             f32x4 s = (f32x4){0.f, 0.f, 0.f, 0.f};
             s = __builtin_amdgcn_mfma_f32_16x16x32_bf16(Ka0, Qb0, s, 0, 0, 0);
             s = __builtin_amdgcn_mfma_f32_16x16x32_bf16(Ka1, Qb1, s, 0, 0, 0);
-            const int dr = rs + a - r + 7;
-#pragma unroll
-            for (int i = 0; i < 4; ++i) { const int kcol = kstart + hh * 16 + quad * 4 + i; const bool ok = (kcol >= cs) && (kcol < cs + 16); const int dc = min(max(kcol - qcol + 15, 0), 30);
-                const float val = ok ? s[i] * 0.125f + rp[dr * 31 + dc] : -1e30f; s[i] = val; mx = fmaxf(mx, val); }
+#pragma unroll
+            for (int i = 0; i < 4; ++i) { const float val = okv[hh * 4 + i] ? s[i] * 0.125f + rpa[dcv[hh * 4 + i]] : -1e30f; s[i] = val; mx = fmaxf(mx, val); }
             sacc[a * 2 + hh] = s;
         }
+    }
     mx = fmaxf(mx, __shfl_xor(mx, 16)); mx = fmaxf(mx, __shfl_xor(mx, 32));
     float sum = 0.f;
 #pragma unroll
@@ -452,29 +462,26 @@
 #pragma unroll
     for (int a = 0; a < 8; ++a) { v4u w; w.x = cvt_pk_bf16(sacc[2 * a][0], sacc[2 * a][1]); w.y = cvt_pk_bf16(sacc[2 * a][2], sacc[2 * a][3]);
         w.z = cvt_pk_bf16(sacc[2 * a + 1][0], sacc[2 * a + 1][1]); w.w = cvt_pk_bf16(sacc[2 * a + 1][2], sacc[2 * a + 1][3]); pb[a] = __builtin_bit_cast(bf16x8, w); }
-    LAS bf16* VT = (LAS bf16*)(lds + h * 17408);
+    LAS bf16* VS = (LAS bf16*)(lds + h * 10240);
     f32x4 oacc[4];
 #pragma unroll
     for (int dt = 0; dt < 4; ++dt) oacc[dt] = (f32x4){0.f, 0.f, 0.f, 0.f};
-#pragma unroll
-    for (int half = 0; half < 2; ++half) {
-        __syncthreads();
-#pragma unroll 4
-        for (int it = 0; it < 16; ++it) { const int idx = it * 64 + lane, key = idx >> 3, dg = idx & 7, al = key >> 5, kc = key & 31;
-            const int tok = base + (rs + half * 4 + al) * 64 + kstart + kc;
-            const v4u vec = *(const v4u*)(PA + (size_t)tok * PA_LD + C_NV + h * 64 + dg * 8);
-            LAS bf16* vp = VT + (dg * 8) * 136 + key;
-            vp[0 * 136] = (bf16)(vec.x & 0xffffu); vp[1 * 136] = (bf16)(vec.x >> 16); vp[2 * 136] = (bf16)(vec.y & 0xffffu); vp[3 * 136] = (bf16)(vec.y >> 16);
-            vp[4 * 136] = (bf16)(vec.z & 0xffffu); vp[5 * 136] = (bf16)(vec.z >> 16); vp[6 * 136] = (bf16)(vec.w & 0xffffu); vp[7 * 136] = (bf16)(vec.w >> 16); }
-        __syncthreads();
-#pragma unroll
-        for (int al = 0; al < 4; ++al)
-#pragma unroll
-            for (int dt = 0; dt < 4; ++dt) { const LAS bf16* p = VT + (dt * 16 + c16) * 136 + al * 32 + quad * 4;
-                const v2u lo = *(const LAS v2u*)p, hi = *(const LAS v2u*)(p + 16);
-                const bf16x8 af = __builtin_bit_cast(bf16x8, (v4u){lo.x, lo.y, hi.x, hi.y});
-                oacc[dt] = __builtin_amdgcn_mfma_f32_16x16x32_bf16(af, pb[half * 4 + al], oacc[dt], 0, 0, 0); }
-    }
+    const int trq = (lane & 15) >> 2, trp = lane & 3;
+    const LAS bf16* trbase = VS + (quad * 4 + trq) * 80 + 4 * trp;
+#pragma unroll
+    for (int qd = 0; qd < 4; ++qd) {
+#pragma unroll
+        for (int it = 0; it < 8; ++it) { const int idx = it * 64 + lane, key = idx >> 3, dg = idx & 7; *(LAS v4u*)(VS + key * 80 + dg * 8) = vbuf[it]; }
+        if (qd < 3) { NA_VLOAD(qd + 1); }
+#pragma unroll
+        for (int al = 0; al < 2; ++al)
+#pragma unroll
+            for (int dt = 0; dt < 4; ++dt) { const LAS bf16* p = trbase + al * 32 * 80 + dt * 16;
+                const v4i16_t lo = __builtin_amdgcn_ds_read_tr16_b64_v4i16((LAS v4i16_t*)p), hi = __builtin_amdgcn_ds_read_tr16_b64_v4i16((LAS v4i16_t*)(p + 16 * 80));
+                const bf16x8 af = {lo[0], lo[1], lo[2], lo[3], hi[0], hi[1], hi[2], hi[3]};
+                oacc[dt] = __builtin_amdgcn_mfma_f32_16x16x32_bf16(af, pb[qd * 2 + al], oacc[dt], 0, 0, 0); }
+    }
+#undef NA_VLOAD
     const float inv = __builtin_amdgcn_rcpf(sum);
 #pragma unroll
     for (int dt = 0; dt < 4; ++dt) { const f32x4 o = oacc[dt] * inv; v2u w; w.x = cvt_pk_bf16(o[0], o[1]); w.y = cvt_pk_bf16(o[2], o[3]);
@@ -598,10 +605,10 @@
         } else if (kind == K_G0) {
             const float* xin = (g < 2 ? args.in[0] : args.in[1]) + (size_t)(g & 1) * TG * D;
             for (int row = gw; row < TG; row += NGW) {
-                const f32x4* xr = (const f32x4*)(xin + (size_t)row * D) + lane; f32x4* xo = (f32x4*)(X + (size_t)row * D) + lane; v2u* bo = (v2u*)(XB + (size_t)row * D) + lane;
+                const f32x4* xr = (const f32x4*)(xin + (size_t)row * D) + lane; v2u* bo = (v2u*)(XB + (size_t)row * D) + lane;
                 float ss = 0.f;
 #pragma unroll
-                for (int j = 0; j < 4; ++j) { const f32x4 v = xr[64 * j]; xo[64 * j] = v; v2u w; w.x = cvt_pk_bf16(v[0], v[1]); w.y = cvt_pk_bf16(v[2], v[3]); bo[64 * j] = w; ss += (v[0] * v[0] + v[1] * v[1]) + (v[2] * v[2] + v[3] * v[3]); }
+                for (int j = 0; j < 4; ++j) { const f32x4 v = xr[64 * j]; v2u w; w.x = cvt_pk_bf16(v[0], v[1]); w.y = cvt_pk_bf16(v[2], v[3]); bo[64 * j] = w; ss += (v[0] * v[0] + v[1] * v[1]) + (v[2] * v[2] + v[3] * v[3]); }
                 ss = wave_sum(ss);
                 if (lane < 16) SSQ[(size_t)row * 16 + lane] = lane == 0 ? ss : 0.f;
             }
@@ -614,7 +621,7 @@
         } else if (kind == K_RES) {
             const int K = (s == 6) ? D : FF; const size_t off = (s == 6) ? OFF_OUT : (s == 1 ? OFF_D1 : OFF_D2);
             pg8::Gemm gm{PA, Wl + off, TG, D, K}; pg8::StaticOrder S; S.init(TG, D, G, bid);
-            pg8::EpiRes E{X, XB, SSQ, (s == 6) ? 1.0f : 0.5f};
+            pg8::EpiRes E{XB, SSQ, (s == 6) ? 1.0f : 0.5f};
 #ifndef NO_RES
             pg8::gemm_phase<pg8::EpiRes, pg8::StaticOrder, true, true>(lds, gm, S, E);
 #endif
@@ -625,25 +632,21 @@
             for (int rep = 0; rep < REP_GEMM; ++rep) pg8::gemm_phase<pg8::EpiProj, pg8::StaticOrder, true, true>(lds, gm, S, E);
 #endif
         } else if (kind == K_M2) {
-            const int nH = (TG / T) * 32;
 #ifndef NO_HG
-            for (int rep = 0; rep < REP_HG; ++rep) for (int it = bid; it < nH; it += G) hgrn2_item(lds, PA, OD, args.in[7], l, it, T, tid);
-#endif
-            LAS int* slot = (LAS int*)(lds + LDS_MISC);
+            for (int rep = 0; rep < REP_HG; ++rep) {
+                if (g < 2) { for (int it = bid; it < 256; it += G) hgrn2_item<2>(lds, PA, OD, args.in[7], l, it, T, tid); }
+                else       { for (int it = bid; it < 256; it += G) hgrn2_item<1>(lds, PA, OD, args.in[7], l, it, T, tid); }
+            }
+#endif
             const float* rpb = args.in[13] + (size_t)l * 8 * 465;
-            for (int rep = 0; rep < REP_NA; ++rep) {
-            unsigned* cnt = (unsigned*)(ws + WS_CTL) + 64 * (1 + g * NLAYER + l) + 16 * rep;
-            for (;;) {
-                __syncthreads();
-                if (tid == 0) *slot = (int)__hip_atomic_fetch_add(cnt, 1u, __ATOMIC_RELAXED, __HIP_MEMORY_SCOPE_AGENT);
-                __syncthreads();
-                const int it = *slot;
-                if (it >= TG / 16) break;
+            const int vcu = (G % 8 == 0) ? (bid % 8) * (G / 8) + bid / 8 : bid;
+            const int nNA = TG / 16, ipb = (nNA + G - 1) / G;
+            for (int rep = 0; rep < REP_NA; ++rep)
+                for (int q = 0; q < ipb; ++q) { const int it = vcu * ipb + q; if (it < nNA) {
 #ifndef NO_NA
-                na_item(lds, PA, rpb, ONA, it, T, tid);
-#endif
-            }
-            }
+                    na_item(lds, PA, rpb, ONA, it, T, tid);
+#endif
+                    __syncthreads(); } }
         } else if (kind == K_M3) {
             const float* gno = args.in[8] + l * 512; const float* cw = args.in[10] + l * 3 * 512; const float* cbias = args.in[11] + l * 512;
             const int c0 = lane * 8;
@@ -685,17 +688,17 @@
             }
         } else if (kind == K_M4) {
             pg8::StaticOrder S; S.init(TG, D, G, bid);
-            { pg8::Gemm gm{OHG, Wl + OFF_HG, TG, D, 512}; pg8::EpiMerge<0> E{PG, OD, PA};
+            { pg8::Gemm gm{OHG, Wl + OFF_HG, TG, D, 512}; pg8::EpiMerge<0> E{PG, PA};
 #ifndef NO_MERGE
             pg8::gemm_phase<pg8::EpiMerge<0>, pg8::StaticOrder, true, true>(lds, gm, S, E);
 #endif
             }
-            { pg8::Gemm gm{OCV, Wl + OFF_CV, TG, D, 512}; pg8::EpiMerge<1> E{PG, OD, PA};
+            { pg8::Gemm gm{OCV, Wl + OFF_CV, TG, D, 512}; pg8::EpiMerge<1> E{PG, PA};
 #ifndef NO_MERGE
             pg8::gemm_phase<pg8::EpiMerge<1>, pg8::StaticOrder, true, true>(lds, gm, S, E);
 #endif
             }
-            { pg8::Gemm gm{ONA, Wl + OFF_NA, TG, D, 512}; pg8::EpiMerge<2> E{PG, OD, PA};
+            { pg8::Gemm gm{ONA, Wl + OFF_NA, TG, D, 512}; pg8::EpiMerge<2> E{PG, PA};
 #ifndef NO_MERGE
             pg8::gemm_phase<pg8::EpiMerge<2>, pg8::StaticOrder, true, true>(lds, gm, S, E);
 #endif
@@ -704,9 +707,9 @@
             const f32x4* fg = (const f32x4*)args.in[19] + lane;
             for (int row = gw; row < TG; row += NGW) {
                 const float rs = pg8::row_rs(SSQ, row);
-                f32x4* xo = (f32x4*)(X + (size_t)row * D) + lane;
-#pragma unroll
-                for (int j = 0; j < 4; ++j) xo[64 * j] = xo[64 * j] * fg[64 * j] * rs;
+                f32x4* xo = (f32x4*)(X + (size_t)row * D) + lane; const v2u* bi = (const v2u*)(XB + (size_t)row * D) + lane;
+#pragma unroll
+                for (int j = 0; j < 4; ++j) { const v2u w = bi[64 * j]; const f32x4 v = {bflo(w.x), bfhi(w.x), bflo(w.y), bfhi(w.y)}; xo[64 * j] = v * fg[64 * j] * rs; }
             }
         }
         if (ph + 1 < hi) { for (int rep = 0; rep < REP_SYNC; ++rep) { if (ph == 0) grid.sync(); else xcd_barrier(xbar); } }
```

Result: faster. 21.66 ms (-5.8%).
